# Optimization experiments

Measured on AMD Instinct MI355X. Metric: run time of the kernel, lower is better.

## Reference

```python
"""One layer of a chunk-causal hybrid streaming-encoder trunk (Hymba-style parallel head groups).

Inputs:
  x          (BATCH, SEQ, D_MODEL)  residual stream
  p          (DEPTH, BATCH, SEQ, PLE_DIM)  per-layer input embeddings
  positions  (BATCH, SEQ) int32     absolute frame positions (streaming offset + index)
  layer parameters stacked along a leading DEPTH axis
Output:
  (BATCH, SEQ, D_MODEL)

Per layer:
  h = RMSNorm_pre(x)
  [sb_q|sb_k|sb_v|sb_gate|c_q|c_kv|k_rope|mla_gate] = h @ W_in      (one combined input projection)
  group A: stick-breaking attention (strictly causal, no positions)  -> head RMSNorm -> * silu(sb_gate)
  group B: multi-head latent attention, low-rank q / kv, decoupled rotary key,
           block-causal chunk mask                                  -> head RMSNorm -> * silu(mla_gate)
  y = concat(A, B) @ W_out                                          (one output projection)
  x = x + RMSNorm_post(y)                                           (sandwich norm)
  x = x + RMSNorm(p[i] @ W_ple) * sigmoid(x @ W_pg + b_pg)          (per-layer input embedding)
"""
import jax, jax.numpy as jnp
from jax import lax
import numpy as np

D_MODEL = 1024
BATCH = 8
SEQ = 4096
DEPTH = 1

CHUNK = 64
Q_BLOCK = 128

HEAD_DIM = 64
N_SB_HEADS = 8
D_SB = N_SB_HEADS * HEAD_DIM
N_MLA_HEADS = 8
QK_NOPE_DIM = 64
QK_ROPE_DIM = 32
V_HEAD_DIM = 64
Q_LORA_RANK = 256
KV_LORA_RANK = 128
D_MLA = N_MLA_HEADS * V_HEAD_DIM
D_MIX = D_SB + D_MLA
ROPE_THETA = 10000.0
PLE_DIM = 256
EPS = 1e-6

IN_SPLITS = (D_SB, D_SB, D_SB, D_SB, Q_LORA_RANK, KV_LORA_RANK, QK_ROPE_DIM, D_MLA)
D_IN = sum(IN_SPLITS)
IN_SPLIT_IDX = tuple(int(v) for v in np.cumsum(IN_SPLITS)[:-1])


def rms_norm(x, g):
    xf = x.astype(jnp.float32)
    y = xf * lax.rsqrt(jnp.mean(xf * xf, axis=-1, keepdims=True) + EPS)
    return (y * g.astype(jnp.float32)).astype(x.dtype)


def head_rms_norm(o, g):
    B, S, H, d = o.shape
    return rms_norm(o, g.reshape(H, d)).reshape(B, S, H * d)


def to_blocks(a):
    B, S = a.shape[:2]
    return a.reshape(B, S // Q_BLOCK, Q_BLOCK, *a.shape[2:]).swapaxes(0, 1)


def from_blocks(a):
    a = a.swapaxes(0, 1)
    return a.reshape(a.shape[0], a.shape[1] * a.shape[2], *a.shape[3:])


def apply_rope(x, positions):
    half = x.shape[-1] // 2
    freq = ROPE_THETA ** (-jnp.arange(half, dtype=jnp.float32) / half)
    ang = positions.astype(jnp.float32)[..., None] * freq
    ang = ang.reshape(ang.shape[:2] + (1,) * (x.ndim - 3) + (half,))
    cos, sin = jnp.cos(ang).astype(x.dtype), jnp.sin(ang).astype(x.dtype)
    x1, x2 = x[..., :half], x[..., half:]
    return jnp.concatenate([x1 * cos - x2 * sin, x2 * cos + x1 * sin], axis=-1)


def stick_breaking_attention(q, k, v):
    S = k.shape[1]
    scale = HEAD_DIM ** -0.5
    key_idx = jnp.arange(S)

    def block(args):
        b_idx, q_blk = args
        z = jnp.einsum('bqhd,bkhd->bhqk', q_blk, k).astype(jnp.float32) * scale
        t_idx = b_idx * Q_BLOCK + jnp.arange(Q_BLOCK)
        past = key_idx[None, :] < t_idx[:, None]
        log_fail = jnp.where(past, jax.nn.log_sigmoid(-z), 0.0)
        suffix = lax.cumsum(log_fail, axis=3, reverse=True) - log_fail
        w = jnp.where(past, jnp.exp(jax.nn.log_sigmoid(z) + suffix), 0.0)
        return jnp.einsum('bhqk,bkhd->bqhd', w.astype(v.dtype), v)

    out = lax.map(block, (jnp.arange(S // Q_BLOCK), to_blocks(q)))
    return from_blocks(out)


def latent_attention(q_nope, q_rope, k_nope, k_rope, v):
    S = k_nope.shape[1]
    scale = (QK_NOPE_DIM + QK_ROPE_DIM) ** -0.5
    key_chunk = jnp.arange(S) // CHUNK

    def block(args):
        b_idx, qn, qr = args
        z = (jnp.einsum('bqhd,bkhd->bhqk', qn, k_nope)
             + jnp.einsum('bqhr,bkr->bhqk', qr, k_rope)).astype(jnp.float32) * scale
        q_chunk = (b_idx * Q_BLOCK + jnp.arange(Q_BLOCK)) // CHUNK
        visible = key_chunk[None, :] <= q_chunk[:, None]
        z = jnp.where(visible, z, -jnp.inf)
        w = jax.nn.softmax(z, axis=-1)
        return jnp.einsum('bhqk,bkhd->bqhd', w.astype(v.dtype), v)

    out = lax.map(block, (jnp.arange(S // Q_BLOCK), to_blocks(q_nope), to_blocks(q_rope)))
    return from_blocks(out)


def setup_inputs(seed: int = 0) -> dict:
    key = jax.random.key(seed)
    ks = jax.random.split(key, 20)

    def w(k, shape, fan_in):
        return jax.random.normal(k, shape, jnp.float32) * fan_in ** -0.5

    def gain(k, n):
        return 1.0 + 0.05 * jax.random.normal(k, (DEPTH, n), jnp.float32)

    x = jax.random.normal(ks[0], (BATCH, SEQ, D_MODEL), jnp.float32)
    p = jax.random.normal(ks[1], (DEPTH, BATCH, SEQ, PLE_DIM), jnp.float32)
    start = jax.random.randint(ks[2], (BATCH, 1), 0, 4096, dtype=jnp.int32)
    positions = start + jnp.arange(SEQ, dtype=jnp.int32)[None, :]
    return {
        'x': x,
        'p': p,
        'positions': positions,
        'norm_pre_g': gain(ks[3], D_MODEL),
        'w_in': w(ks[4], (DEPTH, D_MODEL, D_IN), D_MODEL),
        'q_norm_g': gain(ks[5], Q_LORA_RANK),
        'w_uq': w(ks[6], (DEPTH, Q_LORA_RANK, N_MLA_HEADS * (QK_NOPE_DIM + QK_ROPE_DIM)), Q_LORA_RANK),
        'kv_norm_g': gain(ks[7], KV_LORA_RANK),
        'w_ukv': w(ks[8], (DEPTH, KV_LORA_RANK, N_MLA_HEADS * (QK_NOPE_DIM + V_HEAD_DIM)), KV_LORA_RANK),
        'sb_out_norm_g': gain(ks[9], D_SB),
        'mla_out_norm_g': gain(ks[10], D_MLA),
        'w_out': w(ks[11], (DEPTH, D_MIX, D_MODEL), D_MIX),
        'norm_post_g': gain(ks[12], D_MODEL),
        'w_ple': w(ks[13], (DEPTH, PLE_DIM, D_MODEL), PLE_DIM),
        'ple_norm_g': gain(ks[14], D_MODEL),
        'w_ple_gate': w(ks[15], (DEPTH, D_MODEL, D_MODEL), D_MODEL),
        'b_ple_gate': 0.02 * jax.random.normal(ks[16], (DEPTH, D_MODEL), jnp.float32),
    }


def reference(x, p, positions, norm_pre_g, w_in, q_norm_g, w_uq, kv_norm_g, w_ukv,
              sb_out_norm_g, mla_out_norm_g, w_out, norm_post_g, w_ple, ple_norm_g,
              w_ple_gate, b_ple_gate):
    B, S, _ = x.shape
    for i in range(DEPTH):
        h = rms_norm(x, norm_pre_g[i])
        proj = h @ w_in[i]
        sb_q, sb_k, sb_v, sb_g, c_q, c_kv, k_rope, mla_g = jnp.split(proj, IN_SPLIT_IDX, axis=-1)

        sb_o = stick_breaking_attention(sb_q.reshape(B, S, N_SB_HEADS, HEAD_DIM),
                                        sb_k.reshape(B, S, N_SB_HEADS, HEAD_DIM),
                                        sb_v.reshape(B, S, N_SB_HEADS, HEAD_DIM))
        sb_y = head_rms_norm(sb_o, sb_out_norm_g[i]) * jax.nn.silu(sb_g)

        q = (rms_norm(c_q, q_norm_g[i]) @ w_uq[i]).reshape(B, S, N_MLA_HEADS, QK_NOPE_DIM + QK_ROPE_DIM)
        q_nope, q_rope = q[..., :QK_NOPE_DIM], apply_rope(q[..., QK_NOPE_DIM:], positions)
        kv = (rms_norm(c_kv, kv_norm_g[i]) @ w_ukv[i]).reshape(B, S, N_MLA_HEADS, QK_NOPE_DIM + V_HEAD_DIM)
        k_nope, v = kv[..., :QK_NOPE_DIM], kv[..., QK_NOPE_DIM:]
        k_rope = apply_rope(k_rope, positions)
        mla_o = latent_attention(q_nope, q_rope, k_nope, k_rope, v)
        mla_y = head_rms_norm(mla_o, mla_out_norm_g[i]) * jax.nn.silu(mla_g)

        y = jnp.concatenate([sb_y, mla_y], axis=-1) @ w_out[i]
        x = x + rms_norm(y, norm_post_g[i])

        ple = rms_norm(p[i] @ w_ple[i], ple_norm_g[i])
        x = x + ple * jax.nn.sigmoid(x @ w_ple_gate[i] + b_ple_gate[i])
    return x
```

## Files before the change

### kernel.hip

```cpp
#include <hip/hip_runtime.h>
#include <cstdio>
#include <cstdint>
#include <cmath>
namespace pg8 {
#define PG8_LAS __attribute__((address_space(3)))
typedef unsigned short bf16_t;
typedef short bf16x8 __attribute__((ext_vector_type(8)));
typedef float f32x4 __attribute__((ext_vector_type(4)));
typedef unsigned u32x4 __attribute__((ext_vector_type(4)));
constexpr int BM = 256, BK = 64, HALF = 128, HTB = HALF * BK * 2  , STAGE_BYTES = 8 * HTB, NXCD = 8, WGM = 8;

__host__ __device__ __forceinline__ int lds_byte(int r, int c) { const int st = (r >> 4) * 2 + (c >> 5), rr = r & 15, cc = c & 31, ob = rr * 64 + cc * 2; return st * 1024 + (ob ^ (((ob >> 9) & 1) << 5)); }
__host__ __device__ __forceinline__ void stage_rc(int b, int& R, int& C) { const int st = b / 1024, sb = b % 1024, swz = sb ^ (((sb >> 9) & 1) << 5); R = (st >> 1) * 16 + swz / 64; C = (st & 1) * 32 + (swz % 64) / 2; }
__host__ __device__ __forceinline__ int perm32(int rho) { const int n = rho >> 4, i = rho & 15; return 8 * (i >> 2) + 4 * n + (i & 3); }

struct Unit { int pm, pn; };
struct Gemm { const bf16_t* A; const bf16_t* Bt; int M, N, K; };

struct StaticOrder {
    int nM, nN, nwg, G, c;
    __host__ __device__ void init(int M, int N, int G_, int c_) { nM = M / BM; nN = N / BM; nwg = nM * nN; G = G_; c = c_; }
    __host__ __device__ bool next(int i, Unit& u) const {
        const long L = (long)i * G + c; if (L >= nwg) return false;
        int wgid = (int)L; { const int q = nwg / NXCD, r = nwg % NXCD, xcd = wgid % NXCD, off = wgid / NXCD; wgid = (xcd < r ? xcd * (q + 1) : r * (q + 1) + (xcd - r) * q) + off; }
        const int nig = WGM * nN, gid = wgid / nig, fm = gid * WGM, gsz = (nM - fm) < WGM ? (nM - fm) : WGM;
        u.pm = fm + ((wgid % nig) % gsz); u.pn = (wgid % nig) / gsz; return true;
    }
    __device__ __forceinline__ void a_ready(const Unit&) const {}
    __device__ __forceinline__ void done(const Unit&) const {}
};

__device__ __forceinline__ unsigned cvt_pk_bf16(float lo, float hi) { unsigned r; asm volatile("v_cvt_pk_bf16_f32 %0, %1, %2" : "=v"(r) : "v"(lo), "v"(hi)); return r; }
typedef float f32x2 __attribute__((ext_vector_type(2)));
typedef unsigned u32x2 __attribute__((ext_vector_type(2)));
constexpr float kLog2e = 1.4426950408889634f;
constexpr float kEps = 1e-6f;
constexpr float QS_SB = 0.125f * kLog2e;
constexpr float QS_MLA = 0.10206207261596577f * kLog2e;
__device__ __forceinline__ u32x2 pack4(f32x4 v) { u32x2 w; w.x = cvt_pk_bf16(v[0], v[1]); w.y = cvt_pk_bf16(v[2], v[3]); return w; }
__device__ __forceinline__ float sigmoid_f(float v) { return __builtin_amdgcn_rcpf(1.0f + __builtin_amdgcn_exp2f(-kLog2e * v)); }
__device__ __forceinline__ f32x4 silu4(f32x4 v) { f32x4 o; o[0] = v[0] * sigmoid_f(v[0]); o[1] = v[1] * sigmoid_f(v[1]); o[2] = v[2] * sigmoid_f(v[2]); o[3] = v[3] * sigmoid_f(v[3]); return o; }
__device__ __forceinline__ f32x4 unpack4(u32x2 w) { f32x4 o; o[0] = __uint_as_float(w.x << 16); o[1] = __uint_as_float(w.x & 0xffff0000u); o[2] = __uint_as_float(w.y << 16); o[3] = __uint_as_float(w.y & 0xffff0000u); return o; }
__device__ __forceinline__ float sumsq4(f32x4 v) { return (v[0] * v[0] + v[1] * v[1]) + (v[2] * v[2] + v[3] * v[3]); }
__device__ __forceinline__ void rope4(f32x4& x1, f32x4& x2, const float* cs, int fq) {
    const f32x4 c01 = *(const f32x4*)(cs + 8 * fq), c23 = *(const f32x4*)(cs + 8 * fq + 4);
    const f32x4 co = {c01[0], c01[2], c23[0], c23[2]}, si = {c01[1], c01[3], c23[1], c23[3]};
    const f32x4 a = x1 * co - x2 * si, b = x2 * co + x1 * si;
    x1 = a; x2 = b;
}

struct EpiProj {
    static constexpr bool PERM = false, AFTER_DRAIN = false;
    bf16_t *SBQ, *SBK, *SBV, *GATE, *CQ, *CKV, *MK; float *RQSS, *RKVSS; const float* rpre; const float* cs;
    __device__ __forceinline__ void operator()(const f32x4 (&acc)[2][2][4][2], const Unit& u, int wr, int wc, int fr, int fq) const {
        const int pn = u.pn;
#pragma unroll
        for (int ai = 0; ai < 2; ++ai)
#pragma unroll
            for (int m = 0; m < 4; ++m) {
                const int row = u.pm * BM + ai * HALF + wr * 64 + m * 16 + fr;
                const float rs = rpre[row];
                f32x4 v[2][2];
#pragma unroll
                for (int bj = 0; bj < 2; ++bj)
#pragma unroll
                    for (int n = 0; n < 2; ++n) v[bj][n] = acc[ai][bj][m][n] * rs;
                const int cw = wc * 32 + fq * 4;
                if (pn < 6) {
                    bf16_t* dst = SBQ + (size_t)(pn >> 1) * (size_t)(16u << 20) + (size_t)row * 512 + (pn & 1) * 256 + cw;
                    const float sc = pn < 2 ? QS_SB : 1.0f;
#pragma unroll
                    for (int bj = 0; bj < 2; ++bj)
#pragma unroll
                        for (int n = 0; n < 2; ++n) *(u32x2*)(dst + bj * HALF + n * 16) = pack4(v[bj][n] * sc);
                } else if (pn < 8) {
                    bf16_t* dst = GATE + (size_t)row * 1024 + (pn - 6) * 256 + cw;
#pragma unroll
                    for (int bj = 0; bj < 2; ++bj)
#pragma unroll
                        for (int n = 0; n < 2; ++n) *(u32x2*)(dst + bj * HALF + n * 16) = pack4(silu4(v[bj][n]));
                } else if (pn == 8) {
                    bf16_t* dst = CQ + (size_t)row * 256 + cw; float ss = 0.f;
#pragma unroll
                    for (int bj = 0; bj < 2; ++bj)
#pragma unroll
                        for (int n = 0; n < 2; ++n) { *(u32x2*)(dst + bj * HALF + n * 16) = pack4(v[bj][n]); ss += sumsq4(v[bj][n]); }
                    ss += __shfl_xor(ss, 16); ss += __shfl_xor(ss, 32);
                    if (fq == 0) RQSS[(size_t)row * 4 + wc] = ss;
                } else if (pn == 9) {
                    bf16_t* dst = CKV + (size_t)row * 256 + cw; float ss = 0.f;
#pragma unroll
                    for (int n = 0; n < 2; ++n) { *(u32x2*)(dst + n * 16) = pack4(v[0][n]); *(u32x2*)(dst + HALF + n * 16) = (u32x2){0u, 0u}; ss += sumsq4(v[0][n]); }
                    ss += __shfl_xor(ss, 16); ss += __shfl_xor(ss, 32);
                    if (fq == 0) RKVSS[(size_t)row * 4 + wc] = ss;
                    if (wc == 0) {
                        f32x4 x1 = v[1][0], x2 = v[1][1]; rope4(x1, x2, cs + (size_t)row * 32, fq);
                        const u32x2 w1 = pack4(x1), w2 = pack4(x2);
                        bf16_t* kd = MK + (size_t)row * 768 + 64 + fq * 4;
#pragma unroll
                        for (int h = 0; h < 8; ++h) { *(u32x2*)(kd + h * 96) = w1; *(u32x2*)(kd + h * 96 + 16) = w2; }
                    } else {
                        bf16_t* gd = GATE + (size_t)row * 1024 + 512 + (wc - 1) * 32 + fq * 4;
#pragma unroll
                        for (int n = 0; n < 2; ++n) *(u32x2*)(gd + n * 16) = pack4(silu4(v[1][n]));
                    }
                } else {
                    const int base = 96 + (pn - 10) * 256 + cw;
#pragma unroll
                    for (int bj = 0; bj < 2; ++bj)
#pragma unroll
                        for (int n = 0; n < 2; ++n) { const int idx = base + bj * HALF + n * 16; if (idx < 512) *(u32x2*)(GATE + (size_t)row * 1024 + 512 + idx) = pack4(silu4(v[bj][n])); }
                }
            }
    }
};
struct EpiQ {
    static constexpr bool PERM = false, AFTER_DRAIN = false;
    bf16_t* MQ; const float* RQSS; const float* cs;
    __device__ __forceinline__ void operator()(const f32x4 (&acc)[2][2][4][2], const Unit& u, int wr, int wc, int fr, int fq) const {
#pragma unroll
        for (int ai = 0; ai < 2; ++ai)
#pragma unroll
            for (int m = 0; m < 4; ++m) {
                const int row = u.pm * BM + ai * HALF + wr * 64 + m * 16 + fr;
                const f32x4 s4 = *(const f32x4*)(RQSS + (size_t)row * 4);
                const float rs = QS_MLA * __builtin_amdgcn_rsqf(((s4[0] + s4[1]) + (s4[2] + s4[3])) * (1.0f / 256.0f) + kEps);
#pragma unroll
                for (int bj = 0; bj < 2; ++bj) {
                    const int g = u.pn * 8 + bj * 4 + wc;
                    f32x4 x1 = acc[ai][bj][m][0] * rs, x2 = acc[ai][bj][m][1] * rs;
                    if (g % 3 == 2) rope4(x1, x2, cs + (size_t)row * 32, fq);
                    bf16_t* dst = MQ + (size_t)row * 768 + g * 32 + fq * 4;
                    *(u32x2*)dst = pack4(x1); *(u32x2*)(dst + 16) = pack4(x2);
                }
            }
    }
};
struct EpiKV {
    static constexpr bool PERM = false, AFTER_DRAIN = false;
    bf16_t *MK, *MV; const float* RKVSS;
    __device__ __forceinline__ void operator()(const f32x4 (&acc)[2][2][4][2], const Unit& u, int wr, int wc, int fr, int fq) const {
#pragma unroll
        for (int ai = 0; ai < 2; ++ai)
#pragma unroll
            for (int m = 0; m < 4; ++m) {
                const int row = u.pm * BM + ai * HALF + wr * 64 + m * 16 + fr;
                const f32x4 s4 = *(const f32x4*)(RKVSS + (size_t)row * 4);
                const float rs = __builtin_amdgcn_rsqf(((s4[0] + s4[1]) + (s4[2] + s4[3])) * (1.0f / 128.0f) + kEps);
#pragma unroll
                for (int bj = 0; bj < 2; ++bj) {
                    const int h = u.pn * 2 + bj;
                    bf16_t* dst = (wc < 2) ? (MK + (size_t)row * 768 + h * 96 + wc * 32 + fq * 4) : (MV + (size_t)row * 512 + h * 64 + (wc - 2) * 32 + fq * 4);
#pragma unroll
                    for (int n = 0; n < 2; ++n) *(u32x2*)(dst + n * 16) = pack4(acc[ai][bj][m][n] * rs);
                }
            }
    }
};
struct EpiStat {
    static constexpr bool PERM = false, AFTER_DRAIN = false;
    bf16_t* OUT; float* SS;
    __device__ __forceinline__ void operator()(const f32x4 (&acc)[2][2][4][2], const Unit& u, int wr, int wc, int fr, int fq) const {
#pragma unroll
        for (int ai = 0; ai < 2; ++ai)
#pragma unroll
            for (int m = 0; m < 4; ++m) {
                const int row = u.pm * BM + ai * HALF + wr * 64 + m * 16 + fr;
                bf16_t* dst = OUT + (size_t)row * 1024 + u.pn * BM + wc * 32 + fq * 4; float ss = 0.f;
#pragma unroll
                for (int bj = 0; bj < 2; ++bj)
#pragma unroll
                    for (int n = 0; n < 2; ++n) { *(u32x2*)(dst + bj * HALF + n * 16) = pack4(acc[ai][bj][m][n]); ss += sumsq4(acc[ai][bj][m][n]); }
                ss += __shfl_xor(ss, 16); ss += __shfl_xor(ss, 32);
                if (fq == 0) SS[(size_t)row * 16 + u.pn * 4 + wc] = ss;
            }
    }
};
struct EpiFinal {
    static constexpr bool PERM = false, AFTER_DRAIN = false;
    const float* x; const bf16_t* Y; const bf16_t* PLE; const float* RY; const float* RP; const float* gpost; const float* gple; const float* bias; float* out;
    __device__ __forceinline__ void operator()(const f32x4 (&acc)[2][2][4][2], const Unit& u, int wr, int wc, int fr, int fq) const {
#pragma unroll
        for (int ai = 0; ai < 2; ++ai)
#pragma unroll
            for (int m = 0; m < 4; ++m) {
                const int row = u.pm * BM + ai * HALF + wr * 64 + m * 16 + fr;
                const float ry = RY[row], rp = RP[row];
#pragma unroll
                for (int bj = 0; bj < 2; ++bj)
#pragma unroll
                    for (int n = 0; n < 2; ++n) {
                        const int col = u.pn * BM + bj * HALF + wc * 32 + n * 16 + fq * 4; const size_t off = (size_t)row * 1024 + col;
                        const f32x4 gp = *(const f32x4*)(gpost + col), gl = *(const f32x4*)(gple + col), bb = *(const f32x4*)(bias + col);
                        const f32x4 xv = *(const f32x4*)(x + off); const f32x4 yv = unpack4(*(const u32x2*)(Y + off)), pv = unpack4(*(const u32x2*)(PLE + off));
                        const f32x4 gt = acc[ai][bj][m][n] + bb; f32x4 o;
#pragma unroll
                        for (int e = 0; e < 4; ++e) o[e] = (xv[e] + yv[e] * ry * gp[e]) + pv[e] * rp * gl[e] * sigmoid_f(gt[e]);
                        *(f32x4*)(out + off) = o;
                    }
            }
    }
};
template <class Epi, class Sched, bool ALIGN_EPI = false, bool SP2 = false>
__device__ __forceinline__ void gemm_phase(PG8_LAS unsigned char* lds, const Gemm g, const Sched& S, const Epi& E) {
    const int tid = threadIdx.x, wid = __builtin_amdgcn_readfirstlane(tid >> 6), lane = tid & 63, wr = wid >> 2, wc = wid & 3, fr = lane & 15, fq = lane >> 4;
    const int K = g.K, nt = K / BK;
    unsigned voffA[2], voffB[2];
#pragma unroll
    for (int i = 0; i < 2; ++i) { int R, C; stage_rc(tid * 16 + i * 8192, R, C); const int Rb = Epi::PERM ? ((R & ~31) + perm32(R & 31)) : R;
        voffA[i] = (unsigned)(R * K + C) * 2u; voffB[i] = (unsigned)(Rb * K + C) * 2u; }
    const size_t kstep = (size_t)(BK * 2);
    const size_t hstep = (size_t)HALF * K * 2;
    const size_t tstep = 2 * hstep;
    const unsigned ldsw = (unsigned)wid * 1024u;
    const int aoff = lds_byte(wr * 64 + fr, fq * 8), boff = lds_byte(wc * 32 + fr, fq * 8);
#define PG8_SA(b, h) (((b) * 2 + (h)) * HTB)
#define PG8_SB(b, h) ((4 + (b) * 2 + (h)) * HTB)
#define PG8_STAGE(bufoff, gbase, voff) do { _Pragma("unroll") for (int _i = 0; _i < 2; ++_i) \
        __builtin_amdgcn_global_load_lds((const unsigned*)((const char*)(gbase) + (voff)[_i]), (PG8_LAS unsigned*)(lds + (bufoff) + ldsw + _i * 8192), 16, 0, 0); } while (0)
#define PG8_LDA(dst, b, h) do { _Pragma("unroll") for (int m = 0; m < 4; ++m) _Pragma("unroll") for (int k = 0; k < 2; ++k) dst[m][k] = *(const PG8_LAS bf16x8*)(lds + PG8_SA(b, h) + aoff + m * 2048 + k * 1024); } while (0)
#define PG8_LDB(dst, b, h) do { _Pragma("unroll") for (int n = 0; n < 2; ++n) _Pragma("unroll") for (int k = 0; k < 2; ++k) dst[n][k] = *(const PG8_LAS bf16x8*)(lds + PG8_SB(b, h) + boff + n * 2048 + k * 1024); } while (0)
#define PG8_MMA(ai, bj, At, Bt) do { __builtin_amdgcn_s_setprio(1); _Pragma("unroll") for (int m = 0; m < 4; ++m) _Pragma("unroll") for (int n = 0; n < 2; ++n) _Pragma("unroll") for (int k = 0; k < 2; ++k) \
        acc[ai][bj][m][n] = __builtin_amdgcn_mfma_f32_16x16x32_bf16(Bt[n][k], At[m][k], acc[ai][bj][m][n], 0, 0, 0); __builtin_amdgcn_s_setprio(0); } while (0)
#define PG8_WAIT_V(n) asm volatile("s_waitcnt vmcnt(" #n ")" ::: "memory")
#define PG8_WAIT_L(n) asm volatile("s_waitcnt lgkmcnt(" #n ")" ::: "memory")
#define PG8_BAR __builtin_amdgcn_s_barrier()
#define PG8_SCHED __builtin_amdgcn_sched_barrier(0)
    Unit cur, nxt; int ui = 0;
    if (!S.next(0, cur)) return;
    f32x4 acc[2][2][4][2];
#pragma unroll
    for (int a = 0; a < 2; ++a)
#pragma unroll
        for (int b = 0; b < 2; ++b)
#pragma unroll
            for (int m = 0; m < 4; ++m)
#pragma unroll
                for (int n = 0; n < 2; ++n) acc[a][b][m][n] = (f32x4){0.f, 0.f, 0.f, 0.f};
    bf16x8 At[4][2], B0[2][2], B1[2][2];
    const char* cA = (const char*)g.A + (size_t)cur.pm * tstep; const char* cB = (const char*)g.Bt + (size_t)cur.pn * tstep;
    S.a_ready(cur);
    if constexpr (SP2) {
        PG8_STAGE(PG8_SB(0, 0), cB, voffB); PG8_STAGE(PG8_SB(0, 1), cB + hstep, voffB); PG8_STAGE(PG8_SA(0, 0), cA, voffA); PG8_STAGE(PG8_SA(0, 1), cA + hstep, voffA);
        if (wr == 1) PG8_BAR;
        PG8_WAIT_V(2); PG8_BAR;
        PG8_STAGE(PG8_SB(1, 0), cB + kstep, voffB); PG8_STAGE(PG8_SA(1, 0), cA + kstep, voffA); PG8_STAGE(PG8_SB(1, 1), cB + hstep + kstep, voffB);
        PG8_WAIT_V(6); PG8_BAR;
    } else {
        PG8_STAGE(PG8_SB(0, 0), cB, voffB); PG8_STAGE(PG8_SA(0, 0), cA, voffA); PG8_STAGE(PG8_SB(0, 1), cB + hstep, voffB); PG8_STAGE(PG8_SA(0, 1), cA + hstep, voffA);
        if (wr == 1) PG8_BAR;
        PG8_WAIT_V(4); PG8_BAR;
        PG8_STAGE(PG8_SB(1, 0), cB + kstep, voffB); PG8_STAGE(PG8_SA(1, 0), cA + kstep, voffA); PG8_STAGE(PG8_SB(1, 1), cB + hstep + kstep, voffB);
        PG8_WAIT_V(6); PG8_BAR;
    }
    for (;;) {
        const bool has_next = S.next(ui + 1, nxt);
        const char* nA = has_next ? (const char*)g.A + (size_t)nxt.pm * tstep : cA; const char* nB = has_next ? (const char*)g.Bt + (size_t)nxt.pn * tstep : cB;
        for (int t = 0; t < nt; t += 2) {
            const bool last = (t == nt - 2);
            const char* a1 = cA + (size_t)(t + 1) * kstep;
            const char* a2 = last ? nA : cA + (size_t)(t + 2) * kstep; const char* b2 = last ? nB : cB + (size_t)(t + 2) * kstep;
            const char* a3 = a2 + kstep; const char* b3 = b2 + kstep;
            if (last && has_next) S.a_ready(nxt);
            if constexpr (SP2) {
            PG8_LDB(B0, 0, 0); PG8_LDB(B1, 0, 1); PG8_SCHED; PG8_LDA(At, 0, 0); PG8_STAGE(PG8_SA(1, 1), a1 + hstep, voffA);
            PG8_WAIT_V(8); PG8_WAIT_L(0); PG8_BAR; PG8_MMA(0, 0, At, B0); PG8_MMA(0, 1, At, B1); PG8_BAR; PG8_SCHED;
            PG8_LDA(At, 0, 1); PG8_STAGE(PG8_SB(0, 0), b2, voffB); PG8_STAGE(PG8_SB(0, 1), b2 + hstep, voffB); PG8_STAGE(PG8_SA(0, 0), a2, voffA);
            PG8_WAIT_V(8); PG8_WAIT_L(0); PG8_BAR; PG8_MMA(1, 0, At, B0); PG8_MMA(1, 1, At, B1); PG8_BAR; PG8_SCHED;
            PG8_LDB(B0, 1, 0); PG8_LDB(B1, 1, 1); PG8_SCHED; PG8_LDA(At, 1, 0); PG8_STAGE(PG8_SA(0, 1), a2 + hstep, voffA);
            PG8_WAIT_V(8); PG8_WAIT_L(0); PG8_BAR; PG8_MMA(0, 0, At, B0); PG8_MMA(0, 1, At, B1); PG8_BAR; PG8_SCHED;
            PG8_LDA(At, 1, 1); PG8_STAGE(PG8_SB(1, 0), b3, voffB); PG8_STAGE(PG8_SB(1, 1), b3 + hstep, voffB); PG8_STAGE(PG8_SA(1, 0), a3, voffA);
            PG8_WAIT_V(8); PG8_WAIT_L(0); PG8_BAR; PG8_MMA(1, 0, At, B0); PG8_MMA(1, 1, At, B1); PG8_BAR; PG8_SCHED;
            } else {
            PG8_LDB(B0, 0, 0); PG8_SCHED; PG8_LDA(At, 0, 0); PG8_STAGE(PG8_SA(1, 1), a1 + hstep, voffA);
            PG8_WAIT_L(8); PG8_BAR; PG8_WAIT_L(0); PG8_MMA(0, 0, At, B0); PG8_BAR; PG8_SCHED;
            PG8_LDB(B1, 0, 1); PG8_STAGE(PG8_SB(0, 0), b2, voffB);
            PG8_BAR; PG8_WAIT_L(0); PG8_MMA(0, 1, At, B1); PG8_BAR;
            PG8_LDA(At, 0, 1); PG8_STAGE(PG8_SA(0, 0), a2, voffA);
            PG8_BAR; PG8_WAIT_L(0); PG8_MMA(1, 0, At, B0); PG8_BAR; PG8_SCHED;
            PG8_STAGE(PG8_SB(0, 1), b2 + hstep, voffB);
            PG8_WAIT_V(6); PG8_BAR; PG8_MMA(1, 1, At, B1); PG8_BAR;
            PG8_LDB(B0, 1, 0); PG8_SCHED; PG8_LDA(At, 1, 0); PG8_STAGE(PG8_SA(0, 1), a2 + hstep, voffA);
            PG8_WAIT_L(8); PG8_BAR; PG8_WAIT_L(0); PG8_MMA(0, 0, At, B0); PG8_BAR; PG8_SCHED;
            PG8_LDB(B1, 1, 1); PG8_STAGE(PG8_SB(1, 0), b3, voffB);
            PG8_BAR; PG8_WAIT_L(0); PG8_MMA(0, 1, At, B1); PG8_BAR;
            PG8_LDA(At, 1, 1); PG8_STAGE(PG8_SA(1, 0), a3, voffA);
            PG8_BAR; PG8_WAIT_L(0); PG8_MMA(1, 0, At, B0); PG8_BAR; PG8_SCHED;
            PG8_STAGE(PG8_SB(1, 1), b3 + hstep, voffB);
            PG8_WAIT_V(6); PG8_BAR; PG8_MMA(1, 1, At, B1); PG8_BAR;
            }
        }
        if constexpr (ALIGN_EPI) { if (wr == 0) PG8_BAR; }
        if constexpr (!Epi::AFTER_DRAIN) { E(acc, cur, wr, wc, fr, fq); S.done(cur); }
        if (!has_next) break;
#pragma unroll
        for (int a = 0; a < 2; ++a)
#pragma unroll
            for (int b = 0; b < 2; ++b)
#pragma unroll
                for (int m = 0; m < 4; ++m)
#pragma unroll
                    for (int n = 0; n < 2; ++n) acc[a][b][m][n] = (f32x4){0.f, 0.f, 0.f, 0.f};
        cur = nxt; cA = nA; cB = nB; ++ui;
        if constexpr (ALIGN_EPI) { if (wr == 1) PG8_BAR; }
    }
    PG8_WAIT_V(0);
    if constexpr (!ALIGN_EPI) { if (wr == 0) PG8_BAR; }
    PG8_BAR;
    if constexpr (Epi::AFTER_DRAIN) { E.fused(acc, cur, wr, wc, fr, fq, lds, wid, lane); S.done(cur); }
#undef PG8_SA
#undef PG8_SB
#undef PG8_STAGE
#undef PG8_LDA
#undef PG8_LDB
#undef PG8_MMA
#undef PG8_WAIT_V
#undef PG8_WAIT_L
#undef PG8_BAR
#undef PG8_SCHED
}
}
namespace att {
using bf16x8 = __attribute__((ext_vector_type(8))) short;
using s16x4 = __attribute__((ext_vector_type(4))) short;
using f32x16 = __attribute__((ext_vector_type(16))) float;
using f32x4 = __attribute__((ext_vector_type(4))) float;
using u32x4 = __attribute__((ext_vector_type(4))) unsigned;
typedef unsigned short bf16_t;
#define ALAS __attribute__((address_space(3)))
constexpr int SEQ = 4096, KSLOT = 16384, VSLOT = 8192, NSLOT = 3;
constexpr int L_K = 0, L_V = NSLOT * KSLOT, L_WS = L_V + NSLOT * VSLOT, L_FLAG = L_WS + 8 * 64 * 4, L_OST = L_FLAG + 256, L_END = L_OST + 8 * 8192;
constexpr float kEps = 1e-6f;
constexpr float SB_DONE = 151.0f;
__device__ __forceinline__ int crow(int r, int hi) { return (r & 3) + 8 * (r >> 2) + 4 * hi; }
__device__ __forceinline__ void glds16(const void* gsrc, unsigned lds_dst) { unsigned keep;
    asm volatile("s_mov_b32 %0, m0\n\ts_mov_b32 m0, %2\n\ts_nop 0\n\tglobal_load_lds_dwordx4 %1, off\n\ts_mov_b32 m0, %0" : "=&s"(keep) : "v"(gsrc), "s"(lds_dst) : "memory"); }
typedef float f32x2_t __attribute__((ext_vector_type(2))); typedef __bf16 bf16x2_t __attribute__((ext_vector_type(2)));
__device__ __forceinline__ unsigned cvtpk(float lo, float hi) { f32x2_t v = {lo, hi}; bf16x2_t b = __builtin_convertvector(v, bf16x2_t); return __builtin_bit_cast(unsigned, b); }
#define A_WAIT_BAR(N) asm volatile("s_waitcnt vmcnt(" #N ") lgkmcnt(0)\n\ts_barrier" ::: "memory")

template <int ND0> __device__ __forceinline__ void qkt(f32x16& p0, f32x16& p1, const ALAS char* Kslot, const bf16x8* qr, int r32, int hi) {
    const ALAS char* kb = Kslot + hi * 1024 + r32 * 16;
    p0 = f32x16{}; p1 = f32x16{};
#pragma unroll
    for (int d0 = 0; d0 < ND0; ++d0) {
        const bf16x8 b0 = *(const ALAS bf16x8*)(kb + d0 * 2048);
        const bf16x8 b1 = *(const ALAS bf16x8*)(kb + d0 * 2048 + 512);
        p0 = __builtin_amdgcn_mfma_f32_32x32x16_bf16(b0, qr[d0], p0, 0, 0, 0);
        p1 = __builtin_amdgcn_mfma_f32_32x32x16_bf16(b1, qr[d0], p1, 0, 0, 0);
    }
}
__device__ __forceinline__ void pv(f32x16* o, int vb, bf16x8 pa0, bf16x8 pa1, bf16x8 pa2, bf16x8 pa3) {
#pragma unroll
    for (int d0 = 0; d0 < 2; ++d0) { s16x4 lo[4], hi[4];
#pragma unroll
        for (int ks = 0; ks < 4; ++ks) {
            asm volatile("ds_read_b64_tr_b16 %0,%1 offset:%c2" : "=&v"(lo[ks]) : "v"(vb), "i"(d0 * 4096 + ks * 1024) : "memory");
            asm volatile("ds_read_b64_tr_b16 %0,%1 offset:%c2" : "=&v"(hi[ks]) : "v"(vb), "i"(d0 * 4096 + ks * 1024 + 512) : "memory"); }
        asm volatile("s_waitcnt lgkmcnt(0)" ::: "memory"); __builtin_amdgcn_sched_barrier(0);
#define A_PK(k) (bf16x8){lo[k][0], lo[k][1], lo[k][2], lo[k][3], hi[k][0], hi[k][1], hi[k][2], hi[k][3]}
        o[d0] = __builtin_amdgcn_mfma_f32_32x32x16_bf16(pa0, A_PK(0), o[d0], 0, 0, 0);
        o[d0] = __builtin_amdgcn_mfma_f32_32x32x16_bf16(pa1, A_PK(1), o[d0], 0, 0, 0);
        o[d0] = __builtin_amdgcn_mfma_f32_32x32x16_bf16(pa2, A_PK(2), o[d0], 0, 0, 0);
        o[d0] = __builtin_amdgcn_mfma_f32_32x32x16_bf16(pa3, A_PK(3), o[d0], 0, 0, 0);
#undef A_PK
    }
}
typedef short v4i16_t __attribute__((ext_vector_type(4)));
__device__ __forceinline__ s16x4 vtr(const ALAS char* p) { return __builtin_bit_cast(s16x4, __builtin_amdgcn_ds_read_tr16_b64_v4i16((ALAS v4i16_t*)p)); }
__device__ __forceinline__ float xhalf_sum(float v) { auto rr = __builtin_amdgcn_permlane32_swap(__float_as_uint(v), __float_as_uint(v), false, false); return __uint_as_float(rr[0]) + __uint_as_float(rr[1]); }
__device__ __forceinline__ float xhalf_max(float v) { auto rr = __builtin_amdgcn_permlane32_swap(__float_as_uint(v), __float_as_uint(v), false, false); return fmaxf(__uint_as_float(rr[0]), __uint_as_float(rr[1])); }

template <bool SBK> __device__ __forceinline__ void attn_unit(int b, int h, int qb, const bf16_t* Q, const bf16_t* K, const bf16_t* V, const bf16_t* gate, const float* gnorm, bf16_t* out, int goff, ALAS char* shm) {
    constexpr int DQK = SBK ? 64 : 96, QP = SBK ? 512 : 768, ND0 = DQK / 16;
    const int tid = threadIdx.x, lane = tid & 63, r32 = lane & 31, hi = lane >> 5; const int wid = __builtin_amdgcn_readfirstlane(tid >> 6);
    const long rowbase = (long)b * SEQ; const int q0 = qb * 256;
    const bf16_t* Qw = Q + (rowbase + q0 + wid * 32) * QP + h * DQK;
    const bf16_t* Kh = K + rowbase * QP + h * DQK; const bf16_t* Vh = V + rowbase * 512 + h * 64;
    const unsigned lds0 = (unsigned)(uintptr_t)shm;
    ALAS float* wsf = (ALAS float*)(shm + L_WS) + wid * 64;
    ALAS unsigned* flags = (ALAS unsigned*)(shm + L_FLAG);
    const bf16_t* ksrc = Kh + (long)lane * QP + wid * 8;
    const bf16_t* ksrc2 = Kh + (long)lane * QP + (8 + (wid & 3)) * 8;
    const bf16_t* vsrc = Vh + (long)(16 * (wid & 3) + (lane >> 2)) * 512 + (wid >> 2) * 32 + (lane & 3) * 8;
    const unsigned kdst = lds0 + L_K + wid * 1024, vdst = lds0 + L_V + wid * 1024;
    const int NT = 4 * qb + 4;
    const int tw = 4 * qb + (wid >> 1);
#define A_TILE(i) (SBK ? (NT - 1 - (i)) : (i))
#define A_DMA(i, s) do { const int t_ = A_TILE(i); glds16(ksrc + (long)t_ * 64 * QP, (unsigned)__builtin_amdgcn_readfirstlane(kdst + (s) * KSLOT)); \
        if (!SBK) glds16(ksrc2 + (long)t_ * 64 * QP, (unsigned)__builtin_amdgcn_readfirstlane(kdst + 8192 + (s) * KSLOT)); \
        glds16(vsrc + (long)t_ * 64 * 512, (unsigned)__builtin_amdgcn_readfirstlane(vdst + (s) * VSLOT)); } while (0)
    A_DMA(0, 0); A_DMA(1, 1);
    bf16x8 qr[ND0];
#pragma unroll
    for (int d0 = 0; d0 < ND0; ++d0) qr[d0] = *(const bf16x8*)(Qw + (long)r32 * QP + d0 * 16 + hi * 8);
    f32x16 o[2]; o[0] = f32x16{}; o[1] = f32x16{};
    float m_run = -INFINITY, l_run = 0.f, carry = 0.f;
    const int vb0 = (int)(lds0 + L_V) + ((lane >> 4) & 1) * 32 + (lane & 3) * 8 + (4 * hi + ((lane & 15) >> 2)) * 64;
    int slot = 0;
    for (int i = 0; i < NT; ++i) {
        if (i + 1 < NT) { if (SBK) { A_WAIT_BAR(2); } else { A_WAIT_BAR(3); } } else { A_WAIT_BAR(0); }
        if (SBK && i > 0) {
            const ALAS unsigned* fl = flags + ((i - 1) & 1) * 8; unsigned all = 1u;
#pragma unroll
            for (int w = 0; w < 8; ++w) all &= fl[w];
            if (all) break;
        }
        if (i + 2 < NT) { const int s2 = (slot >= 1) ? slot - 1 : slot + 2; A_DMA(i + 2, s2); }
        const int t = A_TILE(i);
        if (t <= tw) {
            f32x16 p0, p1;
            qkt<ND0>(p0, p1, shm + L_K + slot * KSLOT, qr, r32, hi);
            if (SBK) {
                if (t == tw) { const int qrel = 32 * (wid & 1) + r32;
#pragma unroll
                    for (int r = 0; r < 16; ++r) { const int kv = crow(r, hi); if (kv >= qrel) p0[r] = -INFINITY; if (kv + 32 >= qrel) p1[r] = -INFINITY; } }
                f32x16 s0, s1;
#pragma unroll
                for (int r = 0; r < 16; ++r) {
                    s0[r] = fmaxf(p0[r], 0.f) + __builtin_amdgcn_logf(1.0f + __builtin_amdgcn_exp2f(-fabsf(p0[r])));
                    s1[r] = fmaxf(p1[r], 0.f) + __builtin_amdgcn_logf(1.0f + __builtin_amdgcn_exp2f(-fabsf(p1[r])));
                }
                float lo_[8], up_[8];
#pragma unroll
                for (int i4 = 0; i4 < 8; ++i4) {
                    const float bs = (i4 < 4) ? ((s0[4 * i4] + s0[4 * i4 + 1]) + (s0[4 * i4 + 2] + s0[4 * i4 + 3])) : ((s1[4 * i4 - 16] + s1[4 * i4 - 15]) + (s1[4 * i4 - 14] + s1[4 * i4 - 13]));
                    auto rr = __builtin_amdgcn_permlane32_swap(__float_as_uint(bs), __float_as_uint(bs), false, false);
                    lo_[i4] = __uint_as_float(rr[0]); up_[i4] = __uint_as_float(rr[1]);
                }
                float run = carry;
#pragma unroll
                for (int i4 = 7; i4 >= 0; --i4) {
                    float c = run + (hi == 0 ? up_[i4] : 0.f);
#pragma unroll
                    for (int e = 3; e >= 0; --e) {
                        if (i4 < 4) { c += s0[4 * i4 + e]; p0[4 * i4 + e] = __builtin_amdgcn_exp2f(p0[4 * i4 + e] - c); }
                        else { c += s1[4 * i4 - 16 + e]; p1[4 * i4 - 16 + e] = __builtin_amdgcn_exp2f(p1[4 * i4 - 16 + e] - c); }
                    }
                    run += lo_[i4] + up_[i4];
                }
                carry = run;
            } else {
                float rm = fmaxf(p0[0], p1[0]);
#pragma unroll
                for (int r = 1; r < 16; ++r) rm = fmaxf(rm, fmaxf(p0[r], p1[r]));
                rm = xhalf_max(rm);
                const float m_new = fmaxf(m_run, rm);
                const float alpha = __builtin_amdgcn_exp2f(m_run - m_new);
                float ls = 0.f;
#pragma unroll
                for (int r = 0; r < 16; ++r) { p0[r] = __builtin_amdgcn_exp2f(p0[r] - m_new); p1[r] = __builtin_amdgcn_exp2f(p1[r] - m_new); ls += p0[r] + p1[r]; }
                l_run = l_run * alpha + ls; m_run = m_new;
                if (!__all(alpha == 1.0f)) {
                    if (hi == 0) wsf[r32] = alpha;
#pragma unroll
                    for (int r = 0; r < 16; ++r) { const float f = wsf[crow(r, hi)]; o[0][r] *= f; o[1][r] *= f; }
                }
            }
            u32x4 pw0, pw1, pw2, pw3;
            pw0 = (u32x4){cvtpk(p0[0], p0[1]), cvtpk(p0[2], p0[3]), cvtpk(p0[4], p0[5]), cvtpk(p0[6], p0[7])};
            pw1 = (u32x4){cvtpk(p0[8], p0[9]), cvtpk(p0[10], p0[11]), cvtpk(p0[12], p0[13]), cvtpk(p0[14], p0[15])};
            pw2 = (u32x4){cvtpk(p1[0], p1[1]), cvtpk(p1[2], p1[3]), cvtpk(p1[4], p1[5]), cvtpk(p1[6], p1[7])};
            pw3 = (u32x4){cvtpk(p1[8], p1[9]), cvtpk(p1[10], p1[11]), cvtpk(p1[12], p1[13]), cvtpk(p1[14], p1[15])};
            pv(o, vb0 + slot * VSLOT, __builtin_bit_cast(bf16x8, pw0), __builtin_bit_cast(bf16x8, pw1), __builtin_bit_cast(bf16x8, pw2), __builtin_bit_cast(bf16x8, pw3));
        }
        if (SBK) { const bool done = (t <= tw) && __all(carry > SB_DONE); if (lane == 0) flags[(i & 1) * 8 + wid] = done ? 1u : 0u; }
        slot = (slot == NSLOT - 1) ? 0 : slot + 1;
    }
    A_WAIT_BAR(0);
    float rli[16];
    if (!SBK) {
        const float lt = xhalf_sum(l_run);
        if (hi == 0) wsf[32 + r32] = lt;
#pragma unroll
        for (int r = 0; r < 16; ++r) rli[r] = __builtin_amdgcn_rcpf(wsf[32 + crow(r, hi)]);
    } else {
#pragma unroll
        for (int r = 0; r < 16; ++r) rli[r] = 1.0f;
    }
    ALAS float* stg = (ALAS float*)(shm + L_OST) + wid * 2048;
#pragma unroll
    for (int r = 0; r < 16; ++r) { const int orow = crow(r, hi);
#pragma unroll
        for (int d0 = 0; d0 < 2; ++d0) stg[orow * 64 + d0 * 32 + r32] = o[d0][r] * rli[r]; }
    const long grow0 = rowbase + q0 + wid * 32;
#pragma unroll
    for (int i = 0; i < 4; ++i) {
        const int row = i * 8 + (lane >> 3), ch = lane & 7;
        const f32x4 a = *(const ALAS f32x4*)(stg + row * 64 + ch * 8), c = *(const ALAS f32x4*)(stg + row * 64 + ch * 8 + 4);
        float ss = ((a[0] * a[0] + a[1] * a[1]) + (a[2] * a[2] + a[3] * a[3])) + ((c[0] * c[0] + c[1] * c[1]) + (c[2] * c[2] + c[3] * c[3]));
        ss += __shfl_xor(ss, 1); ss += __shfl_xor(ss, 2); ss += __shfl_xor(ss, 4);
        const float rn = 1.0f / sqrtf(ss * (1.0f / 64.0f) + kEps);
        const size_t off = (size_t)(grow0 + row) * 1024 + goff + h * 64 + ch * 8;
        const u32x4 gv = *(const u32x4*)(gate + off);
        const f32x4 g0 = *(const f32x4*)(gnorm + h * 64 + ch * 8), g1 = *(const f32x4*)(gnorm + h * 64 + ch * 8 + 4);
        float v[8];
#pragma unroll
        for (int e = 0; e < 4; ++e) { v[e] = a[e] * rn * g0[e]; v[4 + e] = c[e] * rn * g1[e]; }
        u32x4 w;
#pragma unroll
        for (int e = 0; e < 4; ++e) { const unsigned gw = gv[e]; w[e] = cvtpk(v[2 * e] * __uint_as_float(gw << 16), v[2 * e + 1] * __uint_as_float(gw & 0xffff0000u)); }
        *(u32x4*)(out + off) = w;
    }
    A_WAIT_BAR(0);
#undef A_TILE
#undef A_DMA
}

constexpr int M_K = 0, M_V = NSLOT * KSLOT, M_WS = M_V + 4 * VSLOT, M_END = M_WS + 8 * 64 * 4;
constexpr float MLA_THR = 8.0f;
#define A_BAR_L() asm volatile("s_waitcnt lgkmcnt(0)\n\ts_barrier" ::: "memory")
__device__ __forceinline__ void mla_unit(int b, int h, int qb, const bf16_t* Q, const bf16_t* K, const bf16_t* V, const bf16_t* gate, const float* gnorm, bf16_t* out, int goff, ALAS char* shm) {
    constexpr int QP = 768, ND0 = 6;
    const int tid = threadIdx.x, lane = tid & 63, r32 = lane & 31, hi = lane >> 5; const int wid = __builtin_amdgcn_readfirstlane(tid >> 6);
    const int grp = wid >> 2;
    const long rowbase = (long)b * SEQ; const int q0 = qb * 256;
    const bf16_t* Qw = Q + (rowbase + q0 + wid * 32) * QP + h * 96;
    const bf16_t* Kh = K + rowbase * QP + h * 96; const bf16_t* Vh = V + rowbase * 512 + h * 64;
    const unsigned lds0 = (unsigned)(uintptr_t)shm;
    ALAS float* wsf = (ALAS float*)(shm + M_WS) + wid * 64;
    const bf16_t* ksrc = Kh + (long)lane * QP + wid * 8;
    const bf16_t* ksrc2 = Kh + (long)lane * QP + (8 + (wid & 3)) * 8;
    const bf16_t* vsrc = Vh + (long)(16 * (wid & 3) + (lane >> 2)) * 512 + (wid >> 2) * 32 + (lane & 3) * 8;
    const unsigned kdst = lds0 + M_K + wid * 1024, vdst = lds0 + M_V + wid * 1024;
    const int NT = 4 * qb + 4, tw = 4 * qb + (wid >> 1);
#define M_DMA(t_) do { const int tt_ = (t_); const int ks_ = tt_ % 3, vs_ = tt_ & 3; glds16(ksrc + (long)tt_ * 64 * QP, (unsigned)__builtin_amdgcn_readfirstlane(kdst + ks_ * KSLOT)); \
        glds16(ksrc2 + (long)tt_ * 64 * QP, (unsigned)__builtin_amdgcn_readfirstlane(kdst + 8192 + ks_ * KSLOT)); \
        glds16(vsrc + (long)tt_ * 64 * 512, (unsigned)__builtin_amdgcn_readfirstlane(vdst + vs_ * VSLOT)); } while (0)
    M_DMA(0); M_DMA(1);
    bf16x8 qr[ND0];
#pragma unroll
    for (int d0 = 0; d0 < ND0; ++d0) qr[d0] = *(const bf16x8*)(Qw + (long)r32 * QP + d0 * 16 + hi * 8);
    f32x16 o[2]; o[0] = f32x16{}; o[1] = f32x16{};
    f32x16 negm = f32x16{}; f32x16 p0 = f32x16{}, p1 = f32x16{};
    u32x4 pw0 = {0u, 0u, 0u, 0u}, pw1 = pw0, pw2 = pw0, pw3 = pw0;
    float m_hat = 0.f, l_run = 0.f; bool need = false;
    const int vb0 = (int)(lds0 + M_V) + ((lane >> 4) & 1) * 32 + (lane & 3) * 8 + (4 * hi + ((lane & 15) >> 2)) * 64;
    const int voff = ((lane >> 4) & 1) * 32 + (lane & 3) * 8 + (4 * hi + ((lane & 15) >> 2)) * 64;
#define M_BAR_EVEN(t_) do { if ((t_) + 1 < NT) { A_WAIT_BAR(3); } else { A_WAIT_BAR(0); } if ((t_) + 2 < NT) M_DMA((t_) + 2); } while (0)
#define M_KLD(d0) do { kf_[2 * (d0)] = *(const ALAS bf16x8*)(kb_ + (d0) * 2048); kf_[2 * (d0) + 1] = *(const ALAS bf16x8*)(kb_ + (d0) * 2048 + 512); } while (0)
#define M_QK(d0) do { p0 = __builtin_amdgcn_mfma_f32_32x32x16_bf16(kf_[2 * (d0)], qr[d0], (d0) == 0 ? negm : p0, 0, 0, 0); p1 = __builtin_amdgcn_mfma_f32_32x32x16_bf16(kf_[2 * (d0) + 1], qr[d0], (d0) == 0 ? negm : p1, 0, 0, 0); } while (0)
#define M_STAGE_A(t_) do { const int ta_ = (t_); \
        const ALAS char* vp_ = shm + M_V + ((ta_ - 1) & 3) * VSLOT + voff; const ALAS char* kb_ = shm + M_K + (ta_ % 3) * KSLOT + hi * 1024 + r32 * 16; \
        s16x4 vl_[4], vh_[4]; bf16x8 kf_[12]; \
        _Pragma("unroll") for (int ks = 0; ks < 4; ++ks) { vl_[ks] = vtr(vp_ + ks * 1024); vh_[ks] = vtr(vp_ + ks * 1024 + 512); } \
        M_KLD(0); M_KLD(1); \
        __builtin_amdgcn_sched_barrier(0); \
        if (need) { _Pragma("unroll") for (int r = 0; r < 16; ++r) { const float f = wsf[crow(r, hi)]; o[0][r] *= f; o[1][r] *= f; } } \
        _Pragma("unroll") for (int ks = 0; ks < 4; ++ks) o[0] = __builtin_amdgcn_mfma_f32_32x32x16_bf16(M_PA(ks), M_VF(ks), o[0], 0, 0, 0); \
        __builtin_amdgcn_sched_barrier(0); \
        M_KLD(2); M_KLD(3); \
        __builtin_amdgcn_sched_barrier(0); \
        M_QK(0); M_QK(1); \
        __builtin_amdgcn_sched_barrier(0); \
        _Pragma("unroll") for (int ks = 0; ks < 4; ++ks) { vl_[ks] = vtr(vp_ + 4096 + ks * 1024); vh_[ks] = vtr(vp_ + 4096 + ks * 1024 + 512); } \
        M_KLD(4); M_KLD(5); \
        __builtin_amdgcn_sched_barrier(0); \
        M_QK(2); M_QK(3); M_QK(4); M_QK(5); \
        _Pragma("unroll") for (int ks = 0; ks < 4; ++ks) o[1] = __builtin_amdgcn_mfma_f32_32x32x16_bf16(M_PA(ks), M_VF(ks), o[1], 0, 0, 0); } while (0)
      \
#define M_STAGE_A_SW(t_, PVON, QKON) do { const int ta_ = (t_); \
        if (PVON) { \
            if (need) { _Pragma("unroll") for (int r = 0; r < 16; ++r) { const float f = wsf[crow(r, hi)]; o[0][r] *= f; o[1][r] *= f; } } \
            pv(o, vb0 + ((ta_ - 1) & 3) * VSLOT, __builtin_bit_cast(bf16x8, pw0), __builtin_bit_cast(bf16x8, pw1), __builtin_bit_cast(bf16x8, pw2), __builtin_bit_cast(bf16x8, pw3)); } \
        if (QKON) { const ALAS char* kb = shm + M_K + (ta_ % 3) * KSLOT + hi * 1024 + r32 * 16; \
            _Pragma("unroll") for (int d0 = 0; d0 < ND0; ++d0) { \
                const bf16x8 b0 = *(const ALAS bf16x8*)(kb + d0 * 2048); const bf16x8 b1 = *(const ALAS bf16x8*)(kb + d0 * 2048 + 512); \
                p0 = __builtin_amdgcn_mfma_f32_32x32x16_bf16(b0, qr[d0], d0 == 0 ? negm : p0, 0, 0, 0); \
                p1 = __builtin_amdgcn_mfma_f32_32x32x16_bf16(b1, qr[d0], d0 == 0 ? negm : p1, 0, 0, 0); } } } while (0)
#define M_PA(k) ((k) == 0 ? __builtin_bit_cast(bf16x8, pw0) : (k) == 1 ? __builtin_bit_cast(bf16x8, pw1) : (k) == 2 ? __builtin_bit_cast(bf16x8, pw2) : __builtin_bit_cast(bf16x8, pw3))
#define M_VF(i) (bf16x8){vl_[i][0], vl_[i][1], vl_[i][2], vl_[i][3], vh_[i][0], vh_[i][1], vh_[i][2], vh_[i][3]}
#define M_STAGE_B(t_, ON) do { const int tb_ = (t_); if (ON) { \
        float a0 = fmaxf(fmaxf(p0[0], p0[1]), p1[0]), a1 = fmaxf(fmaxf(p0[2], p0[3]), p1[1]); a0 = fmaxf(fmaxf(a0, p1[2]), p1[3]); \
        _Pragma("unroll") for (int r = 4; r < 16; r += 4) { a0 = fmaxf(fmaxf(a0, p0[r]), p0[r + 1]); a1 = fmaxf(fmaxf(a1, p0[r + 2]), p0[r + 3]); a0 = fmaxf(fmaxf(a0, p1[r]), p1[r + 1]); a1 = fmaxf(fmaxf(a1, p1[r + 2]), p1[r + 3]); } \
        const float rm = xhalf_max(fmaxf(a0, a1)); \
        need = false; \
        if (tb_ == 0 || __any(rm > MLA_THR)) { \
            const float dl = (tb_ == 0) ? rm : fmaxf(rm, 0.f); \
            m_hat += dl; \
            _Pragma("unroll") for (int r = 0; r < 16; ++r) { p0[r] -= dl; p1[r] -= dl; } \
            _Pragma("unroll") for (int r = 0; r < 16; ++r) negm[r] = -m_hat; \
            if (tb_ > 0) { const float f = __builtin_amdgcn_exp2f(-dl); l_run *= f; if (hi == 0) wsf[r32] = f; need = true; } } \
        float ls0 = 0.f, ls1 = 0.f; \
        _Pragma("unroll") for (int r = 0; r < 16; ++r) { p0[r] = __builtin_amdgcn_exp2f(p0[r]); p1[r] = __builtin_amdgcn_exp2f(p1[r]); ls0 += p0[r]; ls1 += p1[r]; } \
        l_run += ls0 + ls1; \
        pw0 = (u32x4){cvtpk(p0[0], p0[1]), cvtpk(p0[2], p0[3]), cvtpk(p0[4], p0[5]), cvtpk(p0[6], p0[7])}; \
        pw1 = (u32x4){cvtpk(p0[8], p0[9]), cvtpk(p0[10], p0[11]), cvtpk(p0[12], p0[13]), cvtpk(p0[14], p0[15])}; \
        pw2 = (u32x4){cvtpk(p1[0], p1[1]), cvtpk(p1[2], p1[3]), cvtpk(p1[4], p1[5]), cvtpk(p1[6], p1[7])}; \
        pw3 = (u32x4){cvtpk(p1[8], p1[9]), cvtpk(p1[10], p1[11]), cvtpk(p1[12], p1[13]), cvtpk(p1[14], p1[15])}; } } while (0)
    const int tmain = NT - 4;
    if (grp == 0) {
        M_BAR_EVEN(0); M_STAGE_A_SW(0, false, true); A_BAR_L(); M_STAGE_B(0, true);
        int t = 1;
        for (; t < tmain; ++t) { M_BAR_EVEN(t); M_STAGE_A(t); A_BAR_L(); M_STAGE_B(t, true); }
        for (; t <= NT; ++t) { M_BAR_EVEN(t); M_STAGE_A_SW(t, (t - 1 <= tw), (t < NT && t <= tw)); A_BAR_L(); M_STAGE_B(t, (t < NT && t <= tw)); }
    } else {
        M_BAR_EVEN(0); A_BAR_L(); M_STAGE_A_SW(0, false, true);
        M_BAR_EVEN(1); M_STAGE_B(0, true); A_BAR_L(); M_STAGE_A_SW(1, true, true);
        int t = 2;
        for (; t < tmain; ++t) { M_BAR_EVEN(t); M_STAGE_B(t - 1, true); A_BAR_L(); M_STAGE_A(t); }
        for (; t <= NT; ++t) { M_BAR_EVEN(t); M_STAGE_B(t - 1, (t - 1 <= tw)); A_BAR_L(); M_STAGE_A_SW(t, (t - 1 <= tw), (t < NT && t <= tw)); }
    }
#undef M_BAR_EVEN
#undef M_STAGE_A
#undef M_STAGE_A_SW
#undef M_STAGE_B
#undef M_PA
#undef M_KLD
#undef M_QK
#undef M_VF
    A_WAIT_BAR(0);
    const float lt = xhalf_sum(l_run);
    if (hi == 0) wsf[32 + r32] = lt;
    float rli[16];
#pragma unroll
    for (int r = 0; r < 16; ++r) rli[r] = __builtin_amdgcn_rcpf(wsf[32 + crow(r, hi)]);
    ALAS float* stg = (ALAS float*)shm + wid * 2048;
#pragma unroll
    for (int r = 0; r < 16; ++r) { const int orow = crow(r, hi);
#pragma unroll
        for (int d0 = 0; d0 < 2; ++d0) stg[orow * 64 + d0 * 32 + r32] = o[d0][r] * rli[r]; }
    const long grow0 = rowbase + q0 + wid * 32;
#pragma unroll
    for (int i = 0; i < 4; ++i) {
        const int row = i * 8 + (lane >> 3), ch = lane & 7;
        const f32x4 a = *(const ALAS f32x4*)(stg + row * 64 + ch * 8), c = *(const ALAS f32x4*)(stg + row * 64 + ch * 8 + 4);
        float ss = ((a[0] * a[0] + a[1] * a[1]) + (a[2] * a[2] + a[3] * a[3])) + ((c[0] * c[0] + c[1] * c[1]) + (c[2] * c[2] + c[3] * c[3]));
        ss += __shfl_xor(ss, 1); ss += __shfl_xor(ss, 2); ss += __shfl_xor(ss, 4);
        const float rn = 1.0f / sqrtf(ss * (1.0f / 64.0f) + kEps);
        const size_t off = (size_t)(grow0 + row) * 1024 + goff + h * 64 + ch * 8;
        const u32x4 gv = *(const u32x4*)(gate + off);
        const f32x4 g0 = *(const f32x4*)(gnorm + h * 64 + ch * 8), g1 = *(const f32x4*)(gnorm + h * 64 + ch * 8 + 4);
        float v[8];
#pragma unroll
        for (int e = 0; e < 4; ++e) { v[e] = a[e] * rn * g0[e]; v[4 + e] = c[e] * rn * g1[e]; }
        u32x4 w;
#pragma unroll
        for (int e = 0; e < 4; ++e) { const unsigned gw = gv[e]; w[e] = cvtpk(v[2 * e] * __uint_as_float(gw << 16), v[2 * e + 1] * __uint_as_float(gw & 0xffff0000u)); }
        *(u32x4*)(out + off) = w;
    }
    A_WAIT_BAR(0);
#undef M_DMA
}

constexpr int S_RING = 0, S_FLAG = 131072, S_END = 131072 + 256;
__device__ __forceinline__ void sb_unit(int b, int h, int qb, const bf16_t* Q, const bf16_t* K, const bf16_t* V, const bf16_t* gate, const float* gnorm, bf16_t* out, int goff, ALAS char* shm) {
    constexpr int QP = 512;
    const int tid = threadIdx.x, lane = tid & 63, r32 = lane & 31, hi = lane >> 5; const int wid = __builtin_amdgcn_readfirstlane(tid >> 6);
    const int pair = wid >> 1, e2 = wid & 1;
    const long rowbase = (long)b * SEQ; const int q0 = qb * 256;
    const bf16_t* Qw = Q + (rowbase + q0 + wid * 32) * QP + h * 64;
    const bf16_t* Kh = K + rowbase * QP + h * 64; const bf16_t* Vh = V + rowbase * 512 + h * 64;
    const unsigned lds0 = (unsigned)(uintptr_t)shm;
    ALAS unsigned* flags = (ALAS unsigned*)(shm + S_FLAG);
    const int td = 4 * qb + pair;
    const bf16_t* ksrc = Kh + (long)lane * QP + (4 * e2) * 8;
    const bf16_t* vsrc = Vh + (long)(lane >> 2) * 512 + e2 * 32 + (lane & 3) * 8;
    const unsigned ring = lds0 + S_RING + pair * 32768;
    const unsigned kdst = ring + (4 * e2) * 1024, vdst = ring + 8192 + (4 * e2) * 1024;
#define S_DMA(t_, s_) do { const int tt_ = (t_) < 0 ? 0 : (t_); const unsigned so_ = (unsigned)(s_) * 16384u; \
        _Pragma("unroll") for (int c = 0; c < 4; ++c) glds16(ksrc + (long)tt_ * 64 * QP + c * 8, (unsigned)__builtin_amdgcn_readfirstlane(kdst + so_ + c * 1024)); \
        _Pragma("unroll") for (int c = 0; c < 4; ++c) glds16(vsrc + ((long)tt_ * 64 + 16 * c) * 512, (unsigned)__builtin_amdgcn_readfirstlane(vdst + so_ + c * 1024)); } while (0)
    S_DMA(td, 0);
    bf16x8 qr[4];
#pragma unroll
    for (int d0 = 0; d0 < 4; ++d0) qr[d0] = *(const bf16x8*)(Qw + (long)r32 * QP + d0 * 16 + hi * 8);
    f32x16 o[2]; o[0] = f32x16{}; o[1] = f32x16{};
    float carry = 1.0f;
    const int vb0 = (int)ring + 8192 + ((lane >> 4) & 1) * 32 + (lane & 3) * 8 + (4 * hi + ((lane & 15) >> 2)) * 64;
    const int qrel = 32 * e2 + r32;
    const int NI = 4 * qb + 4;
    for (int i = 0; i < NI; ++i) {
        A_WAIT_BAR(0);
        if (i > 0) { const ALAS unsigned* fl = flags + ((i - 1) & 1) * 8; unsigned all = 1u;
#pragma unroll
            for (int w = 0; w < 8; ++w) all &= fl[w];
            if (all) break; }
        const int t = td - i, slot = i & 1;
        if (i + 1 < NI) S_DMA(t - 1, slot ^ 1);
        bool done = true;
        if (t >= 0) {
            f32x16 p0, p1;
            qkt<4>(p0, p1, shm + S_RING + pair * 32768 + slot * 16384, qr, r32, hi);
            if (i == 0) {
#pragma unroll
                for (int r = 0; r < 16; ++r) { const int kv = crow(r, hi); if (kv >= qrel) p0[r] = -INFINITY; if (kv + 32 >= qrel) p1[r] = -INFINITY; } }
            f32x16 u0, u1;
#pragma unroll
            for (int r = 0; r < 16; ++r) { u0[r] = __builtin_amdgcn_rcpf(1.0f + __builtin_amdgcn_exp2f(p0[r])); u1[r] = __builtin_amdgcn_rcpf(1.0f + __builtin_amdgcn_exp2f(p1[r])); }
            float lo_[8], up_[8];
#pragma unroll
            for (int i4 = 0; i4 < 8; ++i4) {
                const float bp = (i4 < 4) ? ((u0[4 * i4] * u0[4 * i4 + 1]) * (u0[4 * i4 + 2] * u0[4 * i4 + 3])) : ((u1[4 * i4 - 16] * u1[4 * i4 - 15]) * (u1[4 * i4 - 14] * u1[4 * i4 - 13]));
                auto rr = __builtin_amdgcn_permlane32_swap(__float_as_uint(bp), __float_as_uint(bp), false, false);
                lo_[i4] = __uint_as_float(rr[0]); up_[i4] = __uint_as_float(rr[1]);
            }
            float run = carry;
#pragma unroll
            for (int i4 = 7; i4 >= 0; --i4) {
                float c = (hi == 0) ? run * up_[i4] : run;
#pragma unroll
                for (int e = 3; e >= 0; --e) {
                    if (i4 < 4) { const float uu = u0[4 * i4 + e]; p0[4 * i4 + e] = (1.0f - uu) * c; c *= uu; }
                    else { const float uu = u1[4 * i4 - 16 + e]; p1[4 * i4 - 16 + e] = (1.0f - uu) * c; c *= uu; }
                }
                run *= lo_[i4] * up_[i4];
            }
            carry = run;
            u32x4 pw0, pw1, pw2, pw3;
            pw0 = (u32x4){cvtpk(p0[0], p0[1]), cvtpk(p0[2], p0[3]), cvtpk(p0[4], p0[5]), cvtpk(p0[6], p0[7])};
            pw1 = (u32x4){cvtpk(p0[8], p0[9]), cvtpk(p0[10], p0[11]), cvtpk(p0[12], p0[13]), cvtpk(p0[14], p0[15])};
            pw2 = (u32x4){cvtpk(p1[0], p1[1]), cvtpk(p1[2], p1[3]), cvtpk(p1[4], p1[5]), cvtpk(p1[6], p1[7])};
            pw3 = (u32x4){cvtpk(p1[8], p1[9]), cvtpk(p1[10], p1[11]), cvtpk(p1[12], p1[13]), cvtpk(p1[14], p1[15])};
            pv(o, vb0 + slot * 16384, __builtin_bit_cast(bf16x8, pw0), __builtin_bit_cast(bf16x8, pw1), __builtin_bit_cast(bf16x8, pw2), __builtin_bit_cast(bf16x8, pw3));
            done = __all(carry < 1.0e-37f) || (t == 0);
        }
        if (lane == 0) flags[(i & 1) * 8 + wid] = done ? 1u : 0u;
    }
    A_WAIT_BAR(0);
    ALAS float* stg = (ALAS float*)shm + wid * 2048;
#pragma unroll
    for (int r = 0; r < 16; ++r) { const int orow = crow(r, hi);
#pragma unroll
        for (int d0 = 0; d0 < 2; ++d0) stg[orow * 64 + d0 * 32 + r32] = o[d0][r]; }
    const long grow0 = rowbase + q0 + wid * 32;
#pragma unroll
    for (int i = 0; i < 4; ++i) {
        const int row = i * 8 + (lane >> 3), ch = lane & 7;
        const f32x4 a = *(const ALAS f32x4*)(stg + row * 64 + ch * 8), c = *(const ALAS f32x4*)(stg + row * 64 + ch * 8 + 4);
        float ss = ((a[0] * a[0] + a[1] * a[1]) + (a[2] * a[2] + a[3] * a[3])) + ((c[0] * c[0] + c[1] * c[1]) + (c[2] * c[2] + c[3] * c[3]));
        ss += __shfl_xor(ss, 1); ss += __shfl_xor(ss, 2); ss += __shfl_xor(ss, 4);
        const float rn = 1.0f / sqrtf(ss * (1.0f / 64.0f) + kEps);
        const size_t off = (size_t)(grow0 + row) * 1024 + goff + h * 64 + ch * 8;
        const u32x4 gv = *(const u32x4*)(gate + off);
        const f32x4 g0 = *(const f32x4*)(gnorm + h * 64 + ch * 8), g1 = *(const f32x4*)(gnorm + h * 64 + ch * 8 + 4);
        float v[8];
#pragma unroll
        for (int e = 0; e < 4; ++e) { v[e] = a[e] * rn * g0[e]; v[4 + e] = c[e] * rn * g1[e]; }
        u32x4 w;
#pragma unroll
        for (int e = 0; e < 4; ++e) { const unsigned gw = gv[e]; w[e] = cvtpk(v[2 * e] * __uint_as_float(gw << 16), v[2 * e + 1] * __uint_as_float(gw & 0xffff0000u)); }
        *(u32x4*)(out + off) = w;
    }
    A_WAIT_BAR(0);
#undef S_DMA
}
}
#include <hip/hip_cooperative_groups.h>
namespace cg = cooperative_groups;
#ifndef MK_N_LAUNCHES
#define MK_N_LAUNCHES 1
#endif
#ifndef REP_MLA
#define REP_MLA 1
#endif
#ifndef REP_SB
#define REP_SB 1
#endif
#ifndef REP_P1
#define REP_P1 1
#endif
#ifndef REP_MISC
#define REP_MISC 1
#endif
#ifndef REP_SYNC
#define REP_SYNC 0
#endif
#ifndef REP_TAIL
#define REP_TAIL 1
#endif
constexpr int NWAVES = 8;
constexpr int N_PHASES = 7;
constexpr int M = 32768, D = 1024, SEQ = 4096, NIN = 2976, NINP = 3072, PLE = 256;
constexpr size_t MiB = 1u << 20;
constexpr size_t WS_A = 0;
constexpr size_t WS_B = 64 * MiB;
constexpr size_t WS_PLE = 128 * MiB;
constexpr size_t WS_SBQ = 192 * MiB, WS_SBK = 224 * MiB, WS_SBV = 256 * MiB;
constexpr size_t WS_MQ = 288 * MiB, WS_MK = 336 * MiB, WS_MV = 384 * MiB;
constexpr size_t WS_PB = 416 * MiB, WS_CQ = 432 * MiB, WS_CKV = 448 * MiB;
constexpr size_t WS_WIN = 464 * MiB;
constexpr size_t WS_WUQ = 470 * MiB;
constexpr size_t WS_WUKV = 471 * MiB;
constexpr size_t WS_WOUT = 472 * MiB;
constexpr size_t WS_WPLE = 474 * MiB;
constexpr size_t WS_WPG = 475 * MiB;
constexpr size_t WS_CS = 477 * MiB;
constexpr size_t WS_RPRE = 481 * MiB;
constexpr size_t WS_RQSS = 482 * MiB;
constexpr size_t WS_RKVSS = 483 * MiB;
constexpr size_t WS_YSS = 484 * MiB;
constexpr size_t WS_PSS = 486 * MiB;
constexpr size_t WS_RY = 488 * MiB, WS_RP = 489 * MiB;
constexpr size_t WS_CTL = 490 * MiB, CTL_ZERO_BYTES = 16384;
constexpr size_t WS_END = 491 * MiB;
constexpr int MISC_OFF = 147456 - 256;
constexpr int LDS_BYTES = 147456;
static_assert(WS_SBK - WS_SBQ == 32 * MiB && WS_SBV - WS_SBK == 32 * MiB, "EpiProj addresses SBK/SBV relative to SBQ");
static_assert(att::L_END <= MISC_OFF && pg8::STAGE_BYTES <= MISC_OFF, "control words");
static_assert(att::M_END <= MISC_OFF && att::S_END <= MISC_OFF, "LDS map");
static_assert(att::L_END <= LDS_BYTES && pg8::STAGE_BYTES <= LDS_BYTES, "LDS map");

typedef unsigned short bf16;
typedef unsigned v4u __attribute__((ext_vector_type(4)));
typedef unsigned v2u __attribute__((ext_vector_type(2)));
typedef float f32x4 __attribute__((ext_vector_type(4)));
#define LAS __attribute__((address_space(3)))
__device__ __forceinline__ unsigned f2bf(float f) { unsigned u = __builtin_bit_cast(unsigned, f); return (u + 0x7fffu + ((u >> 16) & 1u)) >> 16; }
__device__ __forceinline__ unsigned pk2(float lo, float hi) { return f2bf(lo) | (f2bf(hi) << 16); }
__device__ __forceinline__ float wave_sum(float v) {
#pragma unroll
    for (int o = 1; o < 64; o <<= 1) v += __shfl_xor(v, o);
    return v;
}
__device__ __forceinline__ void transpose_item(const float* W, int K, int N, bf16* WT, int ldk, const float* gain, LAS float* scr, int item, int lane) {
    const int nblk = N / 32, kb = item / nblk, nb = item % nblk, k0 = 64 * kb, n0 = 32 * nb;
#pragma unroll 8
    for (int i = 0; i < 32; ++i) { const int kk = 2 * i + (lane >> 5); const float gk = gain ? gain[k0 + kk] : 1.0f; scr[kk * 33 + (lane & 31)] = W[(size_t)(k0 + kk) * N + n0 + (lane & 31)] * gk; }
    asm volatile("s_waitcnt lgkmcnt(0)" ::: "memory");
    const int c = lane & 7;
#pragma unroll
    for (int j = 0; j < 4; ++j) { const int n = (lane >> 3) + 8 * j; const LAS float* s = scr + (8 * c) * 33 + n;
        v4u o; o.x = pk2(s[0 * 33], s[1 * 33]); o.y = pk2(s[2 * 33], s[3 * 33]); o.z = pk2(s[4 * 33], s[5 * 33]); o.w = pk2(s[6 * 33], s[7 * 33]);
        *(v4u*)(WT + (size_t)(n0 + n) * ldk + k0 + 8 * c) = o; }
    asm volatile("s_waitcnt lgkmcnt(0)" ::: "memory");
}

#define XB_TMO      128
#define XB_XCNT(j)  (256  + 64 * (j))
#define XB_XSUB(j)  (1280 + 64 * (j))
#define XB_XGEN(j)  (2304 + 64 * (j))
#define XB_TOP      3328
#define XB_TOPGEN   3392
#define XCD_BAR_WORDS 3456
#define XB_SPIN_CAP (1u << 18)

__device__ __forceinline__ unsigned xb_ld(unsigned* p)              { return __hip_atomic_load(p, __ATOMIC_RELAXED, __HIP_MEMORY_SCOPE_AGENT); }
__device__ __forceinline__ unsigned xb_add(unsigned* p, unsigned v) { return __hip_atomic_fetch_add(p, v, __ATOMIC_RELAXED, __HIP_MEMORY_SCOPE_AGENT); }
__device__ __forceinline__ unsigned xb_xcc_id() { return (unsigned)__builtin_amdgcn_s_getreg((3 << 11) | 20) & 0xFu; }
#define XB_SPIN(cond, bar) do { unsigned _sp = 0; while (cond) { __builtin_amdgcn_s_sleep(1); \
    if ((++_sp & 255u) == 0u) { if (xb_ld(&(bar)[XB_TMO])) break; if (_sp > XB_SPIN_CAP) { atomicAdd(&(bar)[XB_TMO], 1u); break; } } } } while (0)

struct XcdBarrier {
    unsigned* bar; unsigned x;
    volatile LAS unsigned* st;
};

__device__ __forceinline__ XcdBarrier xcd_barrier_post(unsigned* bar, volatile LAS unsigned* st) {
    XcdBarrier b; b.bar = bar; b.x = xb_xcc_id(); b.st = st;
    if (threadIdx.x == 0) (void)xb_add(&bar[XB_XCNT(b.x)], 1u);
    return b;
}
__device__ __forceinline__ void xcd_barrier_complete(unsigned* bar, unsigned x, unsigned& nloc, unsigned& nx) {
    const unsigned G = gridDim.x * gridDim.y * gridDim.z;
    unsigned sum, cnt, mine, sp = 0u;
    for (;;) {
        sum = 0u; cnt = 0u; mine = 0u;
#pragma unroll
        for (unsigned j = 0; j < 16; ++j) { const unsigned c = xb_ld(&bar[XB_XCNT(j)]); sum += c; cnt += (c > 0u) ? 1u : 0u; mine = (j == x) ? c : mine; }
        if (sum == G) break;
        __builtin_amdgcn_s_sleep(1);
        if ((++sp & 255u) == 0u) { if (xb_ld(&bar[XB_TMO])) break; if (sp > XB_SPIN_CAP) { atomicAdd(&bar[XB_TMO], 1u); break; } }
    }
    nloc = mine > 0u ? mine : 1u; nx = cnt > 0u ? cnt : 1u;
}

__device__ __forceinline__ void xcd_barrier(const XcdBarrier& b) {
    asm volatile("s_waitcnt vmcnt(0)" ::: "memory");
    __syncthreads();
    if (threadIdx.x == 0) {
        unsigned* bar = b.bar;
        __builtin_amdgcn_s_waitcnt(0);
        unsigned nloc = b.st[0], nx = b.st[1];
        if (nloc == 0u) { xcd_barrier_complete(bar, b.x, nloc, nx); b.st[0] = nloc; b.st[1] = nx; }
        const unsigned old = xb_add(&bar[XB_XSUB(b.x)], 1u);
        const unsigned gen = old / nloc;
        if (old + 1u == (gen + 1u) * nloc) {
            __builtin_amdgcn_fence(__ATOMIC_RELEASE, "agent");
            asm volatile("s_waitcnt vmcnt(0)" ::: "memory");
            const unsigned og = xb_add(&bar[XB_TOP], 1u);
            const unsigned tg = og / nx;
            if (og + 1u == (tg + 1u) * nx) xb_add(&bar[XB_TOPGEN], 1u);
            else XB_SPIN(xb_ld(&bar[XB_TOPGEN]) == tg, bar);
            __builtin_amdgcn_fence(__ATOMIC_ACQUIRE, "agent");
            xb_add(&bar[XB_XGEN(b.x)], 1u);
            asm volatile("s_waitcnt vmcnt(0)" ::: "memory");
        } else {
            XB_SPIN(xb_ld(&bar[XB_XGEN(b.x)]) == gen, bar);
            __builtin_amdgcn_fence(__ATOMIC_ACQUIRE, "agent");
            asm volatile("s_waitcnt vmcnt(0)" ::: "memory");
        }
    }
    __syncthreads();
}

static_assert(XCD_BAR_WORDS * 4 <= (int)CTL_ZERO_BYTES, "barrier words inside the memset");
__device__ __forceinline__ int opq(int v) { asm volatile("" : "+s"(v)); return v; }
struct Args { const float* in[17]; const int* pos; float* out; unsigned char* ws; int ph_lo, ph_hi; };

__global__ void __launch_bounds__(NWAVES * 64, 2) fwd_kernel(Args args) {
    extern __shared__ __attribute__((aligned(16))) unsigned char lds[];
    const int tid = threadIdx.x, lane = tid & 63, wave = __builtin_amdgcn_readfirstlane(tid >> 6);
    const int G = gridDim.x; const int bx = blockIdx.x; const int vcu = (G % 8 == 0) ? (bx % 8) * (G / 8) + bx / 8 : bx;
    unsigned char* ws = args.ws;
    const float* x = args.in[0]; const float* pin = args.in[1];
    const float* g_pre = args.in[3]; const float* w_in = args.in[4]; const float* g_q = args.in[5]; const float* w_uq = args.in[6]; const float* g_kv = args.in[7]; const float* w_ukv = args.in[8];
    const float* g_sb = args.in[9]; const float* g_mla = args.in[10]; const float* w_out = args.in[11]; const float* g_post = args.in[12]; const float* w_ple = args.in[13]; const float* g_ple = args.in[14];
    const float* w_pg = args.in[15]; const float* b_pg = args.in[16];
    bf16* XB = (bf16*)(ws + WS_A); bf16* MIX = (bf16*)(ws + WS_A); bf16* X1B = (bf16*)(ws + WS_A);
    bf16* GATE = (bf16*)(ws + WS_B); bf16* YB = (bf16*)(ws + WS_B); bf16* PLEB = (bf16*)(ws + WS_PLE);
    bf16* SBQ = (bf16*)(ws + WS_SBQ); bf16* SBK = (bf16*)(ws + WS_SBK); bf16* SBV = (bf16*)(ws + WS_SBV);
    bf16* MQ = (bf16*)(ws + WS_MQ); bf16* MK = (bf16*)(ws + WS_MK); bf16* MV = (bf16*)(ws + WS_MV);
    bf16* PB = (bf16*)(ws + WS_PB); bf16* CQ = (bf16*)(ws + WS_CQ); bf16* CKV = (bf16*)(ws + WS_CKV);
    bf16* WIN = (bf16*)(ws + WS_WIN); bf16* WUQ = (bf16*)(ws + WS_WUQ); bf16* WUKV = (bf16*)(ws + WS_WUKV); bf16* WOUT = (bf16*)(ws + WS_WOUT); bf16* WPLE = (bf16*)(ws + WS_WPLE); bf16* WPG = (bf16*)(ws + WS_WPG);
    float* CS = (float*)(ws + WS_CS); float* RPRE = (float*)(ws + WS_RPRE); float* RQSS = (float*)(ws + WS_RQSS); float* RKVSS = (float*)(ws + WS_RKVSS);
    float* YSS = (float*)(ws + WS_YSS); float* PSS = (float*)(ws + WS_PSS); float* RY = (float*)(ws + WS_RY); float* RP = (float*)(ws + WS_RP);
    const int lo = args.ph_lo, hi = args.ph_hi;
#define IN(k) (lo <= (k) && (k) < hi)
#define SEAM(k) do { if (IN(k) && IN((k) + 1)) { xcd_barrier(bar); } } while (0)
    if (lo < 0) cg::this_grid().sync();
    volatile LAS unsigned* MISC = (volatile LAS unsigned*)((LAS unsigned char*)lds + MISC_OFF);
    if (tid < 8) MISC[tid] = 0u;
    __syncthreads();
    XcdBarrier bar; bar.bar = (unsigned*)(ws + WS_CTL); bar.x = 0; bar.st = nullptr;
    if (hi - lo > 1) bar = xcd_barrier_post((unsigned*)(ws + WS_CTL), MISC);
    const int gw = vcu * NWAVES + wave, NGW = G * NWAVES;

    for (int rep0 = 0; rep0 < REP_MISC; ++rep0)
    if (IN(0)) {
        LAS float* scr = (LAS float*)((LAS unsigned char*)lds + wave * 16384);
        constexpr int I_IN = 16 * 93, I_UQ = 4 * 24, I_UKV = 2 * 32, I_OUT = 16 * 32, I_PLE = 4 * 32, I_PG = 16 * 32;
        constexpr int NITEMS = I_IN + I_UQ + I_UKV + I_OUT + I_PLE + I_PG;
        for (int it = gw; it < NITEMS; it += NGW) {
            int r = it;
            if (r < I_IN) { transpose_item(w_in, 1024, NIN, WIN, 1024, g_pre, scr, r, lane); continue; } r -= I_IN;
            if (r < I_UQ) { transpose_item(w_uq, 256, 768, WUQ, 256, g_q, scr, r, lane); continue; } r -= I_UQ;
            if (r < I_UKV) { transpose_item(w_ukv, 128, 1024, WUKV, 256, g_kv, scr, r, lane); continue; } r -= I_UKV;
            if (r < I_OUT) { transpose_item(w_out, 1024, 1024, WOUT, 1024, nullptr, scr, r, lane); continue; } r -= I_OUT;
            if (r < I_PLE) { transpose_item(w_ple, 256, 1024, WPLE, 256, nullptr, scr, r, lane); continue; } r -= I_PLE;
            transpose_item(w_pg, 1024, 1024, WPG, 1024, nullptr, scr, r, lane);
        }
        const int gt = vcu * (NWAVES * 64) + tid, NGT = G * NWAVES * 64;
        for (int i = gt; i < (NINP - NIN) * 1024 / 8; i += NGT) *(v4u*)(WIN + (size_t)NIN * 1024 + (size_t)i * 8) = (v4u){0u, 0u, 0u, 0u};
        for (int i = gt; i < 1024 * 128 / 8; i += NGT) { const int n = i / 16, c = i % 16; *(v4u*)(WUKV + (size_t)n * 256 + 128 + c * 8) = (v4u){0u, 0u, 0u, 0u}; }
        for (int i = gt; i < M * 16; i += NGT) {
            const int row = i >> 4, k = i & 15;
            const float freq = exp2f(-(float)k * 0.8304820237218407f);
            const float ang = (float)args.pos[row] * freq;
            double tt = (double)ang * 0.15915494309189535; tt -= __builtin_rint(tt);
            const float tf = (float)tt;
            CS[(size_t)i * 2] = __builtin_amdgcn_cosf(tf); CS[(size_t)i * 2 + 1] = __builtin_amdgcn_sinf(tf);
        }
        for (int m = gw; m < M; m += NGW) {
            const f32x4* xr = (const f32x4*)(x + (size_t)m * D) + lane; f32x4 v[4]; float s = 0.f;
#pragma unroll
            for (int j = 0; j < 4; ++j) { v[j] = xr[64 * j]; s += (v[j][0] * v[j][0] + v[j][1] * v[j][1]) + (v[j][2] * v[j][2] + v[j][3] * v[j][3]); }
            s = wave_sum(s);
            if (lane == 0) RPRE[m] = 1.0f / sqrtf(s * (1.0f / D) + 1e-6f);
            v2u* o8 = (v2u*)(XB + (size_t)m * D) + lane;
#pragma unroll
            for (int j = 0; j < 4; ++j) o8[64 * j] = (v2u){pk2(v[j][0], v[j][1]), pk2(v[j][2], v[j][3])};
        }
        for (int i = gt; i < M * PLE / 4; i += NGT) { const f32x4 v = *((const f32x4*)pin + i); *((v2u*)PB + i) = (v2u){pk2(v[0], v[1]), pk2(v[2], v[3])}; }
    }
    SEAM(0);

    if (IN(1)) {
        { pg8::Gemm g{XB, WIN, M, NINP, 1024}; pg8::StaticOrder S; S.init(M, NINP, G, bx);
          pg8::EpiProj E{SBQ, SBK, SBV, GATE, CQ, CKV, MK, RQSS, RKVSS, RPRE, CS};
          pg8::gemm_phase<pg8::EpiProj, pg8::StaticOrder, true, true>((PG8_LAS unsigned char*)lds, g, S, E); }
#if REP_P1 > 1
        { pg8::Gemm g{XB, WIN, M, NINP, 1024}; pg8::StaticOrder S; S.init(M, NINP, G, bx);
          pg8::EpiProj E{SBQ, SBK, SBV, GATE, CQ, CKV, MK, RQSS, RKVSS, RPRE, CS};
          pg8::gemm_phase<pg8::EpiProj, pg8::StaticOrder, true, true>((PG8_LAS unsigned char*)lds, g, S, E); }
#endif
        { pg8::Gemm g{PB, WPLE, M, 1024, opq(256)}; pg8::StaticOrder S; S.init(M, 1024, G, bx);
          pg8::EpiStat E{PLEB, PSS};
          pg8::gemm_phase<pg8::EpiStat, pg8::StaticOrder, true, true>((PG8_LAS unsigned char*)lds, g, S, E); }
#if REP_MISC > 1
        { pg8::Gemm g{PB, WPLE, M, 1024, opq(256)}; pg8::StaticOrder S; S.init(M, 1024, G, bx);
          pg8::EpiStat E{PLEB, PSS};
          pg8::gemm_phase<pg8::EpiStat, pg8::StaticOrder, true, true>((PG8_LAS unsigned char*)lds, g, S, E); }
#endif
    }
    SEAM(1);

    if (IN(2)) {
        { pg8::Gemm g{CQ, WUQ, M, 768, opq(256)}; pg8::StaticOrder S; S.init(M, 768, G, bx);
          pg8::EpiQ E{MQ, RQSS, CS};
          pg8::gemm_phase<pg8::EpiQ, pg8::StaticOrder, true, true>((PG8_LAS unsigned char*)lds, g, S, E); }
        { pg8::Gemm g{CKV, WUKV, M, 1024, opq(256)}; pg8::StaticOrder S; S.init(M, 1024, G, bx);
          pg8::EpiKV E{MK, MV, RKVSS};
          pg8::gemm_phase<pg8::EpiKV, pg8::StaticOrder, true, true>((PG8_LAS unsigned char*)lds, g, S, E); }
#if REP_MISC > 1
        { pg8::Gemm g{CQ, WUQ, M, 768, opq(256)}; pg8::StaticOrder S; S.init(M, 768, G, bx);
          pg8::EpiQ E{MQ, RQSS, CS};
          pg8::gemm_phase<pg8::EpiQ, pg8::StaticOrder, true, true>((PG8_LAS unsigned char*)lds, g, S, E); }
        { pg8::Gemm g{CKV, WUKV, M, 1024, opq(256)}; pg8::StaticOrder S; S.init(M, 1024, G, bx);
          pg8::EpiKV E{MK, MV, RKVSS};
          pg8::gemm_phase<pg8::EpiKV, pg8::StaticOrder, true, true>((PG8_LAS unsigned char*)lds, g, S, E); }
#endif
    }
    SEAM(2);

    if (IN(3)) {
        __attribute__((address_space(3))) char* shm = (__attribute__((address_space(3))) char*)lds;
        for (int rep = 0; rep < REP_MLA; ++rep)
        for (int idx = vcu; idx < 1024; idx += G) {
            const int j = idx >> 8, v = idx & 255, bh = v >> 2, s = v & 3;
            const int qb = (j == 0) ? 15 - s : (j == 1) ? s : (j == 2) ? 8 + s : 7 - s;
            att::mla_unit(bh >> 3, bh & 7, qb, MQ, MK, MV, GATE, g_mla, MIX, 512, shm);
        }
        for (int rep = 0; rep < REP_SB; ++rep)
        for (int idx = vcu; idx < 1024; idx += G) {
            const int bh = idx >> 4, qb = idx & 15;
            att::sb_unit(bh >> 3, bh & 7, qb, SBQ, SBK, SBV, GATE, g_sb, MIX, 0, shm);
        }
    }
    SEAM(3);
    for (int rs_ = 0; rs_ < REP_SYNC; ++rs_) xcd_barrier(bar);

    if (IN(4)) {
        {
        pg8::Gemm g{MIX, WOUT, M, 1024, 1024}; pg8::StaticOrder S; S.init(M, 1024, G, bx);
        pg8::EpiStat E{YB, YSS};
        pg8::gemm_phase<pg8::EpiStat, pg8::StaticOrder, true, true>((PG8_LAS unsigned char*)lds, g, S, E);
        }
#if REP_TAIL > 1
        {
        pg8::Gemm g{MIX, WOUT, M, 1024, 1024}; pg8::StaticOrder S; S.init(M, 1024, G, bx);
        pg8::EpiStat E{YB, YSS};
        pg8::gemm_phase<pg8::EpiStat, pg8::StaticOrder, true, true>((PG8_LAS unsigned char*)lds, g, S, E);
        }
#endif
    }
    SEAM(4);

    if (IN(5)) {
        for (int rep = 0; rep < REP_TAIL; ++rep)
        for (int m = gw; m < M; m += NGW) {
            float sv = (lane < 16) ? YSS[(size_t)m * 16 + lane] : ((lane < 32) ? PSS[(size_t)m * 16 + lane - 16] : 0.f);
            sv += __shfl_xor(sv, 1); sv += __shfl_xor(sv, 2); sv += __shfl_xor(sv, 4); sv += __shfl_xor(sv, 8);
            const float sy = __shfl(sv, 0), sp = __shfl(sv, 16);
            const float ry = 1.0f / sqrtf(sy * (1.0f / 1024.0f) + 1e-6f), rp = 1.0f / sqrtf(sp * (1.0f / 1024.0f) + 1e-6f);
            if (lane == 0) { RY[m] = ry; RP[m] = rp; }
            const f32x4* xr = (const f32x4*)(x + (size_t)m * D) + lane; const v2u* yr = (const v2u*)(YB + (size_t)m * D) + lane; const f32x4* gr = (const f32x4*)g_post + lane;
            v2u* o8 = (v2u*)(X1B + (size_t)m * D) + lane;
#pragma unroll
            for (int j = 0; j < 4; ++j) { const f32x4 xv = xr[64 * j], gv = gr[64 * j]; const v2u yw = yr[64 * j];
                const float y0 = __uint_as_float(yw.x << 16), y1 = __uint_as_float(yw.x & 0xffff0000u), y2 = __uint_as_float(yw.y << 16), y3 = __uint_as_float(yw.y & 0xffff0000u);
                o8[64 * j] = (v2u){pk2(xv[0] + y0 * ry * gv[0], xv[1] + y1 * ry * gv[1]), pk2(xv[2] + y2 * ry * gv[2], xv[3] + y3 * ry * gv[3])}; }
        }
    }
    SEAM(5);

    if (IN(6)) {
        {
        pg8::Gemm g{X1B, WPG, M, 1024, 1024}; pg8::StaticOrder S; S.init(M, 1024, G, bx);
        pg8::EpiFinal E{x, YB, PLEB, RY, RP, g_post, g_ple, b_pg, args.out};
        pg8::gemm_phase<pg8::EpiFinal, pg8::StaticOrder, true, true>((PG8_LAS unsigned char*)lds, g, S, E);
        }
#if REP_TAIL > 1
        {
        pg8::Gemm g{X1B, WPG, M, 1024, 1024}; pg8::StaticOrder S; S.init(M, 1024, G, bx);
        pg8::EpiFinal E{x, YB, PLEB, RY, RP, g_post, g_ple, b_pg, args.out};
        pg8::gemm_phase<pg8::EpiFinal, pg8::StaticOrder, true, true>((PG8_LAS unsigned char*)lds, g, S, E);
        }
#endif
    }
#undef IN
#undef SEAM
}

extern "C" void kernel_launch(void* const* d_in, const int* in_sizes, int n_in, void* d_out, int out_size, void* d_ws, size_t ws_size, hipStream_t stream) {
    static int grid = 0;
    if (grid == 0) {
        if (n_in != 17 || out_size != M * D || ws_size < WS_END) { fprintf(stderr, "kernel_launch: unexpected shapes (n_in %d, out %d, ws %zu); nothing launched\n", n_in, out_size, ws_size); grid = -1; return; }
        int dev = 0, cus = 0, per_cu = 0;
        if (hipGetDevice(&dev) != hipSuccess || hipDeviceGetAttribute(&cus, hipDeviceAttributeMultiprocessorCount, dev) != hipSuccess) { grid = -1; return; }
        if (hipFuncSetAttribute((const void*)fwd_kernel, hipFuncAttributeMaxDynamicSharedMemorySize, LDS_BYTES) != hipSuccess) { fprintf(stderr, "kernel_launch: hipFuncSetAttribute failed\n"); grid = -1; return; }
        if (hipOccupancyMaxActiveBlocksPerMultiprocessor(&per_cu, (const void*)fwd_kernel, NWAVES * 64, LDS_BYTES) != hipSuccess || per_cu < 1) { fprintf(stderr, "kernel_launch: occupancy query says %d blocks per CU\n", per_cu); per_cu = 1; }
        (void)hipGetLastError();
        grid = cus * 1;
    }
    if (grid < 0) return;
    if (hipMemsetAsync((char*)d_ws + WS_CTL, 0, CTL_ZERO_BYTES, stream) != hipSuccess) { fprintf(stderr, "kernel_launch: hipMemsetAsync failed\n"); return; }
    Args a{};
    for (int i = 0; i < 17; ++i) a.in[i] = (const float*)d_in[i];
    a.pos = (const int*)d_in[2]; a.out = (float*)d_out; a.ws = (unsigned char*)d_ws;
#if MK_N_LAUNCHES == 1
    a.ph_lo = 0; a.ph_hi = N_PHASES;
    void* kargs[] = {&a};
    hipError_t e = hipLaunchCooperativeKernel((const void*)fwd_kernel, dim3(grid), dim3(NWAVES * 64), kargs, LDS_BYTES, stream);
    if (e != hipSuccess) fprintf(stderr, "kernel_launch: cooperative launch failed: %s (grid %d)\n", hipGetErrorString(e), grid);
#else
    for (int li = 0; li < N_PHASES; ++li) { a.ph_lo = li; a.ph_hi = li + 1; hipLaunchKernelGGL(fwd_kernel, dim3(grid), dim3(NWAVES * 64), LDS_BYTES, stream, a); }
#endif
}
```

Baseline: 1.031 ms.

## Enable permuted epilogue layout, widen stores to 16 bytes, reload pointers per phase

Turns on PERM for all GEMM epilogues so each lane holds 8 contiguous columns, and replaces paired 8-byte stores with single 16-byte stores. RoPE is reworked around cross-lane shuffles to fit the new layout. Workspace pointers are now re-read from the kernarg segment inside each phase, which is meant to lower register pressure across the persistent kernel. Two elementwise loops process two rows or four items per iteration to raise memory-level parallelism. The phase-5 REP_TAIL loop is dropped. The risks are correctness of the new RoPE lane pairing and extra shuffle cost.

```diff
diff --git a/kernel.hip b/kernel.hip
--- a/kernel.hip
+++ b/kernel.hip
@@ -2,6 +2,30 @@
 #include <cstdio>
 #include <cstdint>
 #include <cmath>
+constexpr int M = 32768, D = 1024, SEQ = 4096, NIN = 2976, NINP = 3072, PLE = 256;
+constexpr size_t MiB = 1u << 20;
+constexpr size_t WS_A = 0;
+constexpr size_t WS_B = 64 * MiB;
+constexpr size_t WS_PLE = 128 * MiB;
+constexpr size_t WS_SBQ = 192 * MiB, WS_SBK = 224 * MiB, WS_SBV = 256 * MiB;
+constexpr size_t WS_MQ = 288 * MiB, WS_MK = 336 * MiB, WS_MV = 384 * MiB;
+constexpr size_t WS_PB = 416 * MiB, WS_CQ = 432 * MiB, WS_CKV = 448 * MiB;
+constexpr size_t WS_WIN = 464 * MiB;
+constexpr size_t WS_WUQ = 470 * MiB;
+constexpr size_t WS_WUKV = 471 * MiB;
+constexpr size_t WS_WOUT = 472 * MiB;
+constexpr size_t WS_WPLE = 474 * MiB;
+constexpr size_t WS_WPG = 475 * MiB;
+constexpr size_t WS_CS = 477 * MiB;
+constexpr size_t WS_RPRE = 481 * MiB;
+constexpr size_t WS_RQSS = 482 * MiB;
+constexpr size_t WS_RKVSS = 483 * MiB;
+constexpr size_t WS_YSS = 484 * MiB;
+constexpr size_t WS_PSS = 486 * MiB;
+constexpr size_t WS_RY = 488 * MiB, WS_RP = 489 * MiB;
+constexpr size_t WS_CTL = 490 * MiB, CTL_ZERO_BYTES = 16384;
+constexpr size_t WS_END = 491 * MiB;
+constexpr int MISC_OFF = 147456 - 256;
 namespace pg8 {
 #define PG8_LAS __attribute__((address_space(3)))
 typedef unsigned short bf16_t;
@@ -42,80 +66,77 @@
 __device__ __forceinline__ f32x4 silu4(f32x4 v) { f32x4 o; o[0] = v[0] * sigmoid_f(v[0]); o[1] = v[1] * sigmoid_f(v[1]); o[2] = v[2] * sigmoid_f(v[2]); o[3] = v[3] * sigmoid_f(v[3]); return o; }
 __device__ __forceinline__ f32x4 unpack4(u32x2 w) { f32x4 o; o[0] = __uint_as_float(w.x << 16); o[1] = __uint_as_float(w.x & 0xffff0000u); o[2] = __uint_as_float(w.y << 16); o[3] = __uint_as_float(w.y & 0xffff0000u); return o; }
 __device__ __forceinline__ float sumsq4(f32x4 v) { return (v[0] * v[0] + v[1] * v[1]) + (v[2] * v[2] + v[3] * v[3]); }
-__device__ __forceinline__ void rope4(f32x4& x1, f32x4& x2, const float* cs, int fq) {
-    const f32x4 c01 = *(const f32x4*)(cs + 8 * fq), c23 = *(const f32x4*)(cs + 8 * fq + 4);
-    const f32x4 co = {c01[0], c01[2], c23[0], c23[2]}, si = {c01[1], c01[3], c23[1], c23[3]};
-    const f32x4 a = x1 * co - x2 * si, b = x2 * co + x1 * si;
-    x1 = a; x2 = b;
+typedef unsigned u32x4e __attribute__((ext_vector_type(4)));
+__device__ __forceinline__ u32x4e pack8(f32x4 a, f32x4 b) { u32x4e w; w.x = cvt_pk_bf16(a[0], a[1]); w.y = cvt_pk_bf16(a[2], a[3]); w.z = cvt_pk_bf16(b[0], b[1]); w.w = cvt_pk_bf16(b[2], b[3]); return w; }
+__device__ __forceinline__ f32x4 rope4p(f32x4 v, const float* c, float sg) {
+    const f32x4 c0 = *(const f32x4*)(c), c1 = *(const f32x4*)(c + 4);
+    f32x4 o;
+    o[0] = v[0] * c0[0] + (__shfl_xor(v[0], 32) * sg) * c0[1]; o[1] = v[1] * c0[2] + (__shfl_xor(v[1], 32) * sg) * c0[3];
+    o[2] = v[2] * c1[0] + (__shfl_xor(v[2], 32) * sg) * c1[1]; o[3] = v[3] * c1[2] + (__shfl_xor(v[3], 32) * sg) * c1[3];
+    return o;
+}
+__device__ __forceinline__ void rope8(f32x4& v0, f32x4& v1, const float* cs, int fq) {
+    const float* c = cs + 16 * (fq & 1); const float sg = (fq < 2) ? -1.0f : 1.0f;
+    v0 = rope4p(v0, c, sg); v1 = rope4p(v1, c + 8, sg);
 }
 
 struct EpiProj {
-    static constexpr bool PERM = false, AFTER_DRAIN = false;
-    bf16_t *SBQ, *SBK, *SBV, *GATE, *CQ, *CKV, *MK; float *RQSS, *RKVSS; const float* rpre; const float* cs;
+    static constexpr bool PERM = true, AFTER_DRAIN = false;
+    unsigned char* ws;
     __device__ __forceinline__ void operator()(const f32x4 (&acc)[2][2][4][2], const Unit& u, int wr, int wc, int fr, int fq) const {
         const int pn = u.pn;
+        bf16_t* const SBQ = (bf16_t*)(ws + WS_SBQ); bf16_t* const GATE = (bf16_t*)(ws + WS_B); bf16_t* const CQ = (bf16_t*)(ws + WS_CQ); bf16_t* const CKV = (bf16_t*)(ws + WS_CKV); bf16_t* const MK = (bf16_t*)(ws + WS_MK);
+        float* const RQSS = (float*)(ws + WS_RQSS); float* const RKVSS = (float*)(ws + WS_RKVSS); const float* const rpre = (const float*)(ws + WS_RPRE); const float* const cs = (const float*)(ws + WS_CS);
 #pragma unroll
         for (int ai = 0; ai < 2; ++ai)
 #pragma unroll
             for (int m = 0; m < 4; ++m) {
                 const int row = u.pm * BM + ai * HALF + wr * 64 + m * 16 + fr;
                 const float rs = rpre[row];
-                f32x4 v[2][2];
-#pragma unroll
-                for (int bj = 0; bj < 2; ++bj)
-#pragma unroll
-                    for (int n = 0; n < 2; ++n) v[bj][n] = acc[ai][bj][m][n] * rs;
-                const int cw = wc * 32 + fq * 4;
+                const int cw = wc * 32 + fq * 8;
+#define PV_(bj, n) (acc[ai][bj][m][n] * rs)
                 if (pn < 6) {
                     bf16_t* dst = SBQ + (size_t)(pn >> 1) * (size_t)(16u << 20) + (size_t)row * 512 + (pn & 1) * 256 + cw;
-                    const float sc = pn < 2 ? QS_SB : 1.0f;
-#pragma unroll
-                    for (int bj = 0; bj < 2; ++bj)
-#pragma unroll
-                        for (int n = 0; n < 2; ++n) *(u32x2*)(dst + bj * HALF + n * 16) = pack4(v[bj][n] * sc);
+                    const float sc = pn < 2 ? QS_SB * rs : rs;
+#pragma unroll
+                    for (int bj = 0; bj < 2; ++bj) *(u32x4e*)(dst + bj * HALF) = pack8(acc[ai][bj][m][0] * sc, acc[ai][bj][m][1] * sc);
                 } else if (pn < 8) {
                     bf16_t* dst = GATE + (size_t)row * 1024 + (pn - 6) * 256 + cw;
 #pragma unroll
-                    for (int bj = 0; bj < 2; ++bj)
-#pragma unroll
-                        for (int n = 0; n < 2; ++n) *(u32x2*)(dst + bj * HALF + n * 16) = pack4(silu4(v[bj][n]));
+                    for (int bj = 0; bj < 2; ++bj) *(u32x4e*)(dst + bj * HALF) = pack8(silu4(PV_(bj, 0)), silu4(PV_(bj, 1)));
                 } else if (pn == 8) {
                     bf16_t* dst = CQ + (size_t)row * 256 + cw; float ss = 0.f;
 #pragma unroll
-                    for (int bj = 0; bj < 2; ++bj)
-#pragma unroll
-                        for (int n = 0; n < 2; ++n) { *(u32x2*)(dst + bj * HALF + n * 16) = pack4(v[bj][n]); ss += sumsq4(v[bj][n]); }
+                    for (int bj = 0; bj < 2; ++bj) { const f32x4 a = PV_(bj, 0), b = PV_(bj, 1); *(u32x4e*)(dst + bj * HALF) = pack8(a, b); ss += sumsq4(a) + sumsq4(b); }
                     ss += __shfl_xor(ss, 16); ss += __shfl_xor(ss, 32);
                     if (fq == 0) RQSS[(size_t)row * 4 + wc] = ss;
                 } else if (pn == 9) {
-                    bf16_t* dst = CKV + (size_t)row * 256 + cw; float ss = 0.f;
-#pragma unroll
-                    for (int n = 0; n < 2; ++n) { *(u32x2*)(dst + n * 16) = pack4(v[0][n]); *(u32x2*)(dst + HALF + n * 16) = (u32x2){0u, 0u}; ss += sumsq4(v[0][n]); }
-                    ss += __shfl_xor(ss, 16); ss += __shfl_xor(ss, 32);
-                    if (fq == 0) RKVSS[(size_t)row * 4 + wc] = ss;
+                    bf16_t* dst = CKV + (size_t)row * 256 + cw;
+                    { const f32x4 a = PV_(0, 0), b = PV_(0, 1);
+                      *(u32x4e*)dst = pack8(a, b); *(u32x4e*)(dst + HALF) = (u32x4e){0u, 0u, 0u, 0u};
+                      float ss = sumsq4(a) + sumsq4(b);
+                      ss += __shfl_xor(ss, 16); ss += __shfl_xor(ss, 32);
+                      if (fq == 0) RKVSS[(size_t)row * 4 + wc] = ss; }
                     if (wc == 0) {
-                        f32x4 x1 = v[1][0], x2 = v[1][1]; rope4(x1, x2, cs + (size_t)row * 32, fq);
-                        const u32x2 w1 = pack4(x1), w2 = pack4(x2);
-                        bf16_t* kd = MK + (size_t)row * 768 + 64 + fq * 4;
-#pragma unroll
-                        for (int h = 0; h < 8; ++h) { *(u32x2*)(kd + h * 96) = w1; *(u32x2*)(kd + h * 96 + 16) = w2; }
+                        f32x4 x0 = PV_(1, 0), x1 = PV_(1, 1); rope8(x0, x1, cs + (size_t)row * 32, fq);
+                        const u32x4e w = pack8(x0, x1);
+                        bf16_t* kd = MK + (size_t)row * 768 + 64 + fq * 8;
+#pragma unroll
+                        for (int h = 0; h < 8; ++h) *(u32x4e*)(kd + h * 96) = w;
                     } else {
-                        bf16_t* gd = GATE + (size_t)row * 1024 + 512 + (wc - 1) * 32 + fq * 4;
-#pragma unroll
-                        for (int n = 0; n < 2; ++n) *(u32x2*)(gd + n * 16) = pack4(silu4(v[1][n]));
+                        *(u32x4e*)(GATE + (size_t)row * 1024 + 512 + (wc - 1) * 32 + fq * 8) = pack8(silu4(PV_(1, 0)), silu4(PV_(1, 1)));
                     }
                 } else {
                     const int base = 96 + (pn - 10) * 256 + cw;
 #pragma unroll
-                    for (int bj = 0; bj < 2; ++bj)
-#pragma unroll
-                        for (int n = 0; n < 2; ++n) { const int idx = base + bj * HALF + n * 16; if (idx < 512) *(u32x2*)(GATE + (size_t)row * 1024 + 512 + idx) = pack4(silu4(v[bj][n])); }
+                    for (int bj = 0; bj < 2; ++bj) { const int idx = base + bj * HALF; if (idx < 512) *(u32x4e*)(GATE + (size_t)row * 1024 + 512 + idx) = pack8(silu4(PV_(bj, 0)), silu4(PV_(bj, 1))); }
                 }
+#undef PV_
             }
     }
 };
 struct EpiQ {
-    static constexpr bool PERM = false, AFTER_DRAIN = false;
+    static constexpr bool PERM = true, AFTER_DRAIN = false;
     bf16_t* MQ; const float* RQSS; const float* cs;
     __device__ __forceinline__ void operator()(const f32x4 (&acc)[2][2][4][2], const Unit& u, int wr, int wc, int fr, int fq) const {
 #pragma unroll
@@ -128,16 +149,15 @@
 #pragma unroll
                 for (int bj = 0; bj < 2; ++bj) {
                     const int g = u.pn * 8 + bj * 4 + wc;
-                    f32x4 x1 = acc[ai][bj][m][0] * rs, x2 = acc[ai][bj][m][1] * rs;
-                    if (g % 3 == 2) rope4(x1, x2, cs + (size_t)row * 32, fq);
-                    bf16_t* dst = MQ + (size_t)row * 768 + g * 32 + fq * 4;
-                    *(u32x2*)dst = pack4(x1); *(u32x2*)(dst + 16) = pack4(x2);
+                    f32x4 x0 = acc[ai][bj][m][0] * rs, x1 = acc[ai][bj][m][1] * rs;
+                    if (g % 3 == 2) rope8(x0, x1, cs + (size_t)row * 32, fq);
+                    *(u32x4e*)(MQ + (size_t)row * 768 + g * 32 + fq * 8) = pack8(x0, x1);
                 }
             }
     }
 };
 struct EpiKV {
-    static constexpr bool PERM = false, AFTER_DRAIN = false;
+    static constexpr bool PERM = true, AFTER_DRAIN = false;
     bf16_t *MK, *MV; const float* RKVSS;
     __device__ __forceinline__ void operator()(const f32x4 (&acc)[2][2][4][2], const Unit& u, int wr, int wc, int fr, int fq) const {
 #pragma unroll
@@ -150,15 +170,14 @@
 #pragma unroll
                 for (int bj = 0; bj < 2; ++bj) {
                     const int h = u.pn * 2 + bj;
-                    bf16_t* dst = (wc < 2) ? (MK + (size_t)row * 768 + h * 96 + wc * 32 + fq * 4) : (MV + (size_t)row * 512 + h * 64 + (wc - 2) * 32 + fq * 4);
-#pragma unroll
-                    for (int n = 0; n < 2; ++n) *(u32x2*)(dst + n * 16) = pack4(acc[ai][bj][m][n] * rs);
+                    bf16_t* dst = (wc < 2) ? (MK + (size_t)row * 768 + h * 96 + wc * 32 + fq * 8) : (MV + (size_t)row * 512 + h * 64 + (wc - 2) * 32 + fq * 8);
+                    *(u32x4e*)dst = pack8(acc[ai][bj][m][0] * rs, acc[ai][bj][m][1] * rs);
                 }
             }
     }
 };
 struct EpiStat {
-    static constexpr bool PERM = false, AFTER_DRAIN = false;
+    static constexpr bool PERM = true, AFTER_DRAIN = false;
     bf16_t* OUT; float* SS;
     __device__ __forceinline__ void operator()(const f32x4 (&acc)[2][2][4][2], const Unit& u, int wr, int wc, int fr, int fq) const {
 #pragma unroll
@@ -166,18 +185,18 @@
 #pragma unroll
             for (int m = 0; m < 4; ++m) {
                 const int row = u.pm * BM + ai * HALF + wr * 64 + m * 16 + fr;
-                bf16_t* dst = OUT + (size_t)row * 1024 + u.pn * BM + wc * 32 + fq * 4; float ss = 0.f;
-#pragma unroll
-                for (int bj = 0; bj < 2; ++bj)
-#pragma unroll
-                    for (int n = 0; n < 2; ++n) { *(u32x2*)(dst + bj * HALF + n * 16) = pack4(acc[ai][bj][m][n]); ss += sumsq4(acc[ai][bj][m][n]); }
+                bf16_t* dst = OUT + (size_t)row * 1024 + u.pn * BM + wc * 32 + fq * 8; float ss = 0.f;
+#pragma unroll
+                for (int bj = 0; bj < 2; ++bj) { const f32x4 v0 = acc[ai][bj][m][0], v1 = acc[ai][bj][m][1];
+                    u32x4e w; w.x = cvt_pk_bf16(v0[0], v0[1]); w.y = cvt_pk_bf16(v0[2], v0[3]); w.z = cvt_pk_bf16(v1[0], v1[1]); w.w = cvt_pk_bf16(v1[2], v1[3]);
+                    *(u32x4e*)(dst + bj * HALF) = w; ss += sumsq4(v0) + sumsq4(v1); }
                 ss += __shfl_xor(ss, 16); ss += __shfl_xor(ss, 32);
                 if (fq == 0) SS[(size_t)row * 16 + u.pn * 4 + wc] = ss;
             }
     }
 };
 struct EpiFinal {
-    static constexpr bool PERM = false, AFTER_DRAIN = false;
+    static constexpr bool PERM = true, AFTER_DRAIN = false;
     const float* x; const bf16_t* Y; const bf16_t* PLE; const float* RY; const float* RP; const float* gpost; const float* gple; const float* bias; float* out;
     __device__ __forceinline__ void operator()(const f32x4 (&acc)[2][2][4][2], const Unit& u, int wr, int wc, int fr, int fq) const {
 #pragma unroll
@@ -187,17 +206,20 @@
                 const int row = u.pm * BM + ai * HALF + wr * 64 + m * 16 + fr;
                 const float ry = RY[row], rp = RP[row];
 #pragma unroll
-                for (int bj = 0; bj < 2; ++bj)
+                for (int bj = 0; bj < 2; ++bj) {
+                    const int col = u.pn * BM + bj * HALF + wc * 32 + fq * 8; const size_t off = (size_t)row * 1024 + col;
+                    const u32x4e yw = *(const u32x4e*)(Y + off), pw = *(const u32x4e*)(PLE + off);
 #pragma unroll
                     for (int n = 0; n < 2; ++n) {
-                        const int col = u.pn * BM + bj * HALF + wc * 32 + n * 16 + fq * 4; const size_t off = (size_t)row * 1024 + col;
-                        const f32x4 gp = *(const f32x4*)(gpost + col), gl = *(const f32x4*)(gple + col), bb = *(const f32x4*)(bias + col);
-                        const f32x4 xv = *(const f32x4*)(x + off); const f32x4 yv = unpack4(*(const u32x2*)(Y + off)), pv = unpack4(*(const u32x2*)(PLE + off));
+                        const f32x4 gp = *(const f32x4*)(gpost + col + 4 * n), gl = *(const f32x4*)(gple + col + 4 * n), bb = *(const f32x4*)(bias + col + 4 * n);
+                        const f32x4 xv = *(const f32x4*)(x + off + 4 * n);
+                        const f32x4 yv = unpack4((u32x2){n == 0 ? yw.x : yw.z, n == 0 ? yw.y : yw.w}), pv = unpack4((u32x2){n == 0 ? pw.x : pw.z, n == 0 ? pw.y : pw.w});
                         const f32x4 gt = acc[ai][bj][m][n] + bb; f32x4 o;
 #pragma unroll
                         for (int e = 0; e < 4; ++e) o[e] = (xv[e] + yv[e] * ry * gp[e]) + pv[e] * rp * gl[e] * sigmoid_f(gt[e]);
-                        *(f32x4*)(out + off) = o;
+                        *(f32x4*)(out + off + 4 * n) = o;
                     }
+                }
             }
     }
 };
@@ -771,30 +793,6 @@
 #endif
 constexpr int NWAVES = 8;
 constexpr int N_PHASES = 7;
-constexpr int M = 32768, D = 1024, SEQ = 4096, NIN = 2976, NINP = 3072, PLE = 256;
-constexpr size_t MiB = 1u << 20;
-constexpr size_t WS_A = 0;
-constexpr size_t WS_B = 64 * MiB;
-constexpr size_t WS_PLE = 128 * MiB;
-constexpr size_t WS_SBQ = 192 * MiB, WS_SBK = 224 * MiB, WS_SBV = 256 * MiB;
-constexpr size_t WS_MQ = 288 * MiB, WS_MK = 336 * MiB, WS_MV = 384 * MiB;
-constexpr size_t WS_PB = 416 * MiB, WS_CQ = 432 * MiB, WS_CKV = 448 * MiB;
-constexpr size_t WS_WIN = 464 * MiB;
-constexpr size_t WS_WUQ = 470 * MiB;
-constexpr size_t WS_WUKV = 471 * MiB;
-constexpr size_t WS_WOUT = 472 * MiB;
-constexpr size_t WS_WPLE = 474 * MiB;
-constexpr size_t WS_WPG = 475 * MiB;
-constexpr size_t WS_CS = 477 * MiB;
-constexpr size_t WS_RPRE = 481 * MiB;
-constexpr size_t WS_RQSS = 482 * MiB;
-constexpr size_t WS_RKVSS = 483 * MiB;
-constexpr size_t WS_YSS = 484 * MiB;
-constexpr size_t WS_PSS = 486 * MiB;
-constexpr size_t WS_RY = 488 * MiB, WS_RP = 489 * MiB;
-constexpr size_t WS_CTL = 490 * MiB, CTL_ZERO_BYTES = 16384;
-constexpr size_t WS_END = 491 * MiB;
-constexpr int MISC_OFF = 147456 - 256;
 constexpr int LDS_BYTES = 147456;
 static_assert(WS_SBK - WS_SBQ == 32 * MiB && WS_SBV - WS_SBK == 32 * MiB, "EpiProj addresses SBK/SBV relative to SBQ");
 static_assert(att::L_END <= MISC_OFF && pg8::STAGE_BYTES <= MISC_OFF, "control words");
@@ -898,23 +896,25 @@
 __device__ __forceinline__ int opq(int v) { asm volatile("" : "+s"(v)); return v; }
 struct Args { const float* in[17]; const int* pos; float* out; unsigned char* ws; int ph_lo, ph_hi; };
 
+typedef const Args __attribute__((address_space(4)))* ArgsK;
+#define PHASE_PTRS \
+    ArgsK ap_ = (ArgsK)__builtin_amdgcn_kernarg_segment_ptr(); asm volatile("" : "+s"(ap_)); unsigned char* ws = ap_->ws; const int* posp = ap_->pos; float* outp = ap_->out; \
+    const float* x = ap_->in[0]; const float* pin = ap_->in[1]; \
+    const float* g_pre = ap_->in[3]; const float* w_in = ap_->in[4]; const float* g_q = ap_->in[5]; const float* w_uq = ap_->in[6]; const float* g_kv = ap_->in[7]; const float* w_ukv = ap_->in[8]; \
+    const float* g_sb = ap_->in[9]; const float* g_mla = ap_->in[10]; const float* w_out = ap_->in[11]; const float* g_post = ap_->in[12]; const float* w_ple = ap_->in[13]; const float* g_ple = ap_->in[14]; \
+    const float* w_pg = ap_->in[15]; const float* b_pg = ap_->in[16]; \
+    bf16* XB = (bf16*)(ws + WS_A); bf16* MIX = (bf16*)(ws + WS_A); bf16* X1B = (bf16*)(ws + WS_A); \
+    bf16* GATE = (bf16*)(ws + WS_B); bf16* YB = (bf16*)(ws + WS_B); bf16* PLEB = (bf16*)(ws + WS_PLE); \
+    bf16* SBQ = (bf16*)(ws + WS_SBQ); bf16* SBK = (bf16*)(ws + WS_SBK); bf16* SBV = (bf16*)(ws + WS_SBV); \
+    bf16* MQ = (bf16*)(ws + WS_MQ); bf16* MK = (bf16*)(ws + WS_MK); bf16* MV = (bf16*)(ws + WS_MV); \
+    bf16* PB = (bf16*)(ws + WS_PB); bf16* CQ = (bf16*)(ws + WS_CQ); bf16* CKV = (bf16*)(ws + WS_CKV); \
+    bf16* WIN = (bf16*)(ws + WS_WIN); bf16* WUQ = (bf16*)(ws + WS_WUQ); bf16* WUKV = (bf16*)(ws + WS_WUKV); bf16* WOUT = (bf16*)(ws + WS_WOUT); bf16* WPLE = (bf16*)(ws + WS_WPLE); bf16* WPG = (bf16*)(ws + WS_WPG); \
+    float* CS = (float*)(ws + WS_CS); float* RPRE = (float*)(ws + WS_RPRE); float* RQSS = (float*)(ws + WS_RQSS); float* RKVSS = (float*)(ws + WS_RKVSS); \
+    float* YSS = (float*)(ws + WS_YSS); float* PSS = (float*)(ws + WS_PSS); float* RY = (float*)(ws + WS_RY); float* RP = (float*)(ws + WS_RP);
 __global__ void __launch_bounds__(NWAVES * 64, 2) fwd_kernel(Args args) {
     extern __shared__ __attribute__((aligned(16))) unsigned char lds[];
     const int tid = threadIdx.x, lane = tid & 63, wave = __builtin_amdgcn_readfirstlane(tid >> 6);
     const int G = gridDim.x; const int bx = blockIdx.x; const int vcu = (G % 8 == 0) ? (bx % 8) * (G / 8) + bx / 8 : bx;
-    unsigned char* ws = args.ws;
-    const float* x = args.in[0]; const float* pin = args.in[1];
-    const float* g_pre = args.in[3]; const float* w_in = args.in[4]; const float* g_q = args.in[5]; const float* w_uq = args.in[6]; const float* g_kv = args.in[7]; const float* w_ukv = args.in[8];
-    const float* g_sb = args.in[9]; const float* g_mla = args.in[10]; const float* w_out = args.in[11]; const float* g_post = args.in[12]; const float* w_ple = args.in[13]; const float* g_ple = args.in[14];
-    const float* w_pg = args.in[15]; const float* b_pg = args.in[16];
-    bf16* XB = (bf16*)(ws + WS_A); bf16* MIX = (bf16*)(ws + WS_A); bf16* X1B = (bf16*)(ws + WS_A);
-    bf16* GATE = (bf16*)(ws + WS_B); bf16* YB = (bf16*)(ws + WS_B); bf16* PLEB = (bf16*)(ws + WS_PLE);
-    bf16* SBQ = (bf16*)(ws + WS_SBQ); bf16* SBK = (bf16*)(ws + WS_SBK); bf16* SBV = (bf16*)(ws + WS_SBV);
-    bf16* MQ = (bf16*)(ws + WS_MQ); bf16* MK = (bf16*)(ws + WS_MK); bf16* MV = (bf16*)(ws + WS_MV);
-    bf16* PB = (bf16*)(ws + WS_PB); bf16* CQ = (bf16*)(ws + WS_CQ); bf16* CKV = (bf16*)(ws + WS_CKV);
-    bf16* WIN = (bf16*)(ws + WS_WIN); bf16* WUQ = (bf16*)(ws + WS_WUQ); bf16* WUKV = (bf16*)(ws + WS_WUKV); bf16* WOUT = (bf16*)(ws + WS_WOUT); bf16* WPLE = (bf16*)(ws + WS_WPLE); bf16* WPG = (bf16*)(ws + WS_WPG);
-    float* CS = (float*)(ws + WS_CS); float* RPRE = (float*)(ws + WS_RPRE); float* RQSS = (float*)(ws + WS_RQSS); float* RKVSS = (float*)(ws + WS_RKVSS);
-    float* YSS = (float*)(ws + WS_YSS); float* PSS = (float*)(ws + WS_PSS); float* RY = (float*)(ws + WS_RY); float* RP = (float*)(ws + WS_RP);
     const int lo = args.ph_lo, hi = args.ph_hi;
 #define IN(k) (lo <= (k) && (k) < hi)
 #define SEAM(k) do { if (IN(k) && IN((k) + 1)) { xcd_barrier(bar); } } while (0)
@@ -922,12 +922,13 @@
     volatile LAS unsigned* MISC = (volatile LAS unsigned*)((LAS unsigned char*)lds + MISC_OFF);
     if (tid < 8) MISC[tid] = 0u;
     __syncthreads();
-    XcdBarrier bar; bar.bar = (unsigned*)(ws + WS_CTL); bar.x = 0; bar.st = nullptr;
-    if (hi - lo > 1) bar = xcd_barrier_post((unsigned*)(ws + WS_CTL), MISC);
+    XcdBarrier bar; bar.bar = (unsigned*)(args.ws + WS_CTL); bar.x = 0; bar.st = nullptr;
+    if (hi - lo > 1) bar = xcd_barrier_post((unsigned*)(args.ws + WS_CTL), MISC);
     const int gw = vcu * NWAVES + wave, NGW = G * NWAVES;
 
     for (int rep0 = 0; rep0 < REP_MISC; ++rep0)
     if (IN(0)) {
+        PHASE_PTRS
         LAS float* scr = (LAS float*)((LAS unsigned char*)lds + wave * 16384);
         constexpr int I_IN = 16 * 93, I_UQ = 4 * 24, I_UKV = 2 * 32, I_OUT = 16 * 32, I_PLE = 4 * 32, I_PG = 16 * 32;
         constexpr int NITEMS = I_IN + I_UQ + I_UKV + I_OUT + I_PLE + I_PG;
@@ -946,32 +947,42 @@
         for (int i = gt; i < M * 16; i += NGT) {
             const int row = i >> 4, k = i & 15;
             const float freq = exp2f(-(float)k * 0.8304820237218407f);
-            const float ang = (float)args.pos[row] * freq;
+            const float ang = (float)posp[row] * freq;
             double tt = (double)ang * 0.15915494309189535; tt -= __builtin_rint(tt);
             const float tf = (float)tt;
             CS[(size_t)i * 2] = __builtin_amdgcn_cosf(tf); CS[(size_t)i * 2 + 1] = __builtin_amdgcn_sinf(tf);
         }
-        for (int m = gw; m < M; m += NGW) {
-            const f32x4* xr = (const f32x4*)(x + (size_t)m * D) + lane; f32x4 v[4]; float s = 0.f;
-#pragma unroll
-            for (int j = 0; j < 4; ++j) { v[j] = xr[64 * j]; s += (v[j][0] * v[j][0] + v[j][1] * v[j][1]) + (v[j][2] * v[j][2] + v[j][3] * v[j][3]); }
-            s = wave_sum(s);
-            if (lane == 0) RPRE[m] = 1.0f / sqrtf(s * (1.0f / D) + 1e-6f);
-            v2u* o8 = (v2u*)(XB + (size_t)m * D) + lane;
-#pragma unroll
-            for (int j = 0; j < 4; ++j) o8[64 * j] = (v2u){pk2(v[j][0], v[j][1]), pk2(v[j][2], v[j][3])};
-        }
-        for (int i = gt; i < M * PLE / 4; i += NGT) { const f32x4 v = *((const f32x4*)pin + i); *((v2u*)PB + i) = (v2u){pk2(v[0], v[1]), pk2(v[2], v[3])}; }
+        for (int m = gw; m < M; m += 2 * NGW) {
+            const int m2 = (m + NGW < M) ? m + NGW : m;
+            const f32x4* xr = (const f32x4*)(x + (size_t)m * D) + lane; const f32x4* xr2 = (const f32x4*)(x + (size_t)m2 * D) + lane; f32x4 v[4], w[4]; float s = 0.f, s2 = 0.f;
+#pragma unroll
+            for (int j = 0; j < 4; ++j) { v[j] = xr[64 * j]; w[j] = xr2[64 * j]; }
+#pragma unroll
+            for (int j = 0; j < 4; ++j) { s += (v[j][0] * v[j][0] + v[j][1] * v[j][1]) + (v[j][2] * v[j][2] + v[j][3] * v[j][3]); s2 += (w[j][0] * w[j][0] + w[j][1] * w[j][1]) + (w[j][2] * w[j][2] + w[j][3] * w[j][3]); }
+            s = wave_sum(s); s2 = wave_sum(s2);
+            if (lane == 0) { RPRE[m] = 1.0f / sqrtf(s * (1.0f / D) + 1e-6f); RPRE[m2] = 1.0f / sqrtf(s2 * (1.0f / D) + 1e-6f); }
+            v2u* o8 = (v2u*)(XB + (size_t)m * D) + lane; v2u* o82 = (v2u*)(XB + (size_t)m2 * D) + lane;
+#pragma unroll
+            for (int j = 0; j < 4; ++j) { o8[64 * j] = (v2u){pk2(v[j][0], v[j][1]), pk2(v[j][2], v[j][3])}; o82[64 * j] = (v2u){pk2(w[j][0], w[j][1]), pk2(w[j][2], w[j][3])}; }
+        }
+        for (int i = gt; i < M * PLE / 4; i += 4 * NGT) {
+            f32x4 v[4];
+#pragma unroll
+            for (int j = 0; j < 4; ++j) { const int ij = (i + j * NGT < M * PLE / 4) ? i + j * NGT : i; v[j] = *((const f32x4*)pin + ij); }
+#pragma unroll
+            for (int j = 0; j < 4; ++j) { const int ij = (i + j * NGT < M * PLE / 4) ? i + j * NGT : i; *((v2u*)PB + ij) = (v2u){pk2(v[j][0], v[j][1]), pk2(v[j][2], v[j][3])}; }
+        }
     }
     SEAM(0);
 
     if (IN(1)) {
+        PHASE_PTRS
         { pg8::Gemm g{XB, WIN, M, NINP, 1024}; pg8::StaticOrder S; S.init(M, NINP, G, bx);
-          pg8::EpiProj E{SBQ, SBK, SBV, GATE, CQ, CKV, MK, RQSS, RKVSS, RPRE, CS};
+          pg8::EpiProj E{ws};
           pg8::gemm_phase<pg8::EpiProj, pg8::StaticOrder, true, true>((PG8_LAS unsigned char*)lds, g, S, E); }
 #if REP_P1 > 1
         { pg8::Gemm g{XB, WIN, M, NINP, 1024}; pg8::StaticOrder S; S.init(M, NINP, G, bx);
-          pg8::EpiProj E{SBQ, SBK, SBV, GATE, CQ, CKV, MK, RQSS, RKVSS, RPRE, CS};
+          pg8::EpiProj E{ws};
           pg8::gemm_phase<pg8::EpiProj, pg8::StaticOrder, true, true>((PG8_LAS unsigned char*)lds, g, S, E); }
 #endif
         { pg8::Gemm g{PB, WPLE, M, 1024, opq(256)}; pg8::StaticOrder S; S.init(M, 1024, G, bx);
@@ -986,6 +997,7 @@
     SEAM(1);
 
     if (IN(2)) {
+        PHASE_PTRS
         { pg8::Gemm g{CQ, WUQ, M, 768, opq(256)}; pg8::StaticOrder S; S.init(M, 768, G, bx);
           pg8::EpiQ E{MQ, RQSS, CS};
           pg8::gemm_phase<pg8::EpiQ, pg8::StaticOrder, true, true>((PG8_LAS unsigned char*)lds, g, S, E); }
@@ -1004,6 +1016,7 @@
     SEAM(2);
 
     if (IN(3)) {
+        PHASE_PTRS
         __attribute__((address_space(3))) char* shm = (__attribute__((address_space(3))) char*)lds;
         for (int rep = 0; rep < REP_MLA; ++rep)
         for (int idx = vcu; idx < 1024; idx += G) {
@@ -1021,6 +1034,7 @@
     for (int rs_ = 0; rs_ < REP_SYNC; ++rs_) xcd_barrier(bar);
 
     if (IN(4)) {
+        PHASE_PTRS
         {
         pg8::Gemm g{MIX, WOUT, M, 1024, 1024}; pg8::StaticOrder S; S.init(M, 1024, G, bx);
         pg8::EpiStat E{YB, YSS};
@@ -1037,8 +1051,11 @@
     SEAM(4);
 
     if (IN(5)) {
-        for (int rep = 0; rep < REP_TAIL; ++rep)
-        for (int m = gw; m < M; m += NGW) {
+        PHASE_PTRS
+        for (int mm = gw; mm < M; mm += 2 * NGW) {
+#pragma unroll
+          for (int half = 0; half < 2; ++half) {
+            const int m = (half == 0) ? mm : ((mm + NGW < M) ? mm + NGW : mm);
             float sv = (lane < 16) ? YSS[(size_t)m * 16 + lane] : ((lane < 32) ? PSS[(size_t)m * 16 + lane - 16] : 0.f);
             sv += __shfl_xor(sv, 1); sv += __shfl_xor(sv, 2); sv += __shfl_xor(sv, 4); sv += __shfl_xor(sv, 8);
             const float sy = __shfl(sv, 0), sp = __shfl(sv, 16);
@@ -1050,20 +1067,22 @@
             for (int j = 0; j < 4; ++j) { const f32x4 xv = xr[64 * j], gv = gr[64 * j]; const v2u yw = yr[64 * j];
                 const float y0 = __uint_as_float(yw.x << 16), y1 = __uint_as_float(yw.x & 0xffff0000u), y2 = __uint_as_float(yw.y << 16), y3 = __uint_as_float(yw.y & 0xffff0000u);
                 o8[64 * j] = (v2u){pk2(xv[0] + y0 * ry * gv[0], xv[1] + y1 * ry * gv[1]), pk2(xv[2] + y2 * ry * gv[2], xv[3] + y3 * ry * gv[3])}; }
+          }
         }
     }
     SEAM(5);
 
     if (IN(6)) {
+        PHASE_PTRS
         {
         pg8::Gemm g{X1B, WPG, M, 1024, 1024}; pg8::StaticOrder S; S.init(M, 1024, G, bx);
-        pg8::EpiFinal E{x, YB, PLEB, RY, RP, g_post, g_ple, b_pg, args.out};
+        pg8::EpiFinal E{x, YB, PLEB, RY, RP, g_post, g_ple, b_pg, outp};
         pg8::gemm_phase<pg8::EpiFinal, pg8::StaticOrder, true, true>((PG8_LAS unsigned char*)lds, g, S, E);
         }
 #if REP_TAIL > 1
         {
         pg8::Gemm g{X1B, WPG, M, 1024, 1024}; pg8::StaticOrder S; S.init(M, 1024, G, bx);
-        pg8::EpiFinal E{x, YB, PLEB, RY, RP, g_post, g_ple, b_pg, args.out};
+        pg8::EpiFinal E{x, YB, PLEB, RY, RP, g_post, g_ple, b_pg, outp};
         pg8::gemm_phase<pg8::EpiFinal, pg8::StaticOrder, true, true>((PG8_LAS unsigned char*)lds, g, S, E);
         }
 #endif
```

Result: faster. 976.3 us (-5.3%).
